# Kernel tuning notes

Measured on AMD Instinct MI355X. Metric: run time of the kernel, lower is better.

Reference implementation:

```python
"""One inference step of a hybrid flow-matching backbone (DEPTH layers, shared weights) for two request groups.

Trunk: post-norm DeepNorm residual x <- LayerNorm(ALPHA*x + (1+gate)*W_out(mixer(x*(1+scale)+shift))), with adaLN shift/scale/gate from SiLU(cond) @ w_mod[i] + b_mod[i].
  even layers: one combined input projection split between a bidirectional Mamba-2 SSD mixer (A; 16 heads x 64, 4 B/C groups, d_state 128, centred width-3 depthwise conv on x/B/C, SiLU output gate + gated RMSNorm) and a short gated convolution mixer (B; y = Bg * conv3(Cg * h) * SiLU(g)); outputs concatenated into one output projection.
  odd layers: multi-scale pooling mixer (C; 4 channel groups, centred mean over 2/4/8/16 positions minus token, per-group linear, per-channel scale, SiLU gate path).
Context tokens are modulated by c_ctx and read only context; latent tokens are modulated by c, carry a fixed 2-D sin-cos grid position embedding and read the context only through the SSD scan states (each direction's latent scan starts from that direction's final context state).

Inputs:
  x_prompt  (BATCH, SEQ, D_MODEL)          context tokens of new requests
  x_sample  (DEC_BATCH, DEC_SEQ, D_MODEL)  noisy latent tokens (grid GRID_W wide)
  state_ssd (DEC_BATCH, N_EVEN, 2, N_HEADS_A, HEADDIM, D_STATE)  cached final context SSD states [layer, direction]
  c (DEC_BATCH, D_MODEL), c_ctx (D_MODEL,), then weights.
Outputs (tuple):
  y_prompt      (BATCH, SEQ, D_MODEL)
  y_sample      (DEC_BATCH, DEC_SEQ, D_MODEL)
  new_state_ssd (BATCH, N_EVEN, 2, N_HEADS_A, HEADDIM, D_STATE)
"""
import math
import jax, jax.numpy as jnp
from jax import lax

D_MODEL = 1024
BATCH = 16
SEQ = 256
DEPTH = 4
DEC_BATCH = 8
DEC_SEQ = 1024

GRID_W = 64
N_EVEN = (DEPTH + 1) // 2
N_ODD = DEPTH // 2
D_A = D_MODEL
HEADDIM = 64
N_HEADS_A = D_A // HEADDIM
N_GROUPS_A = 4
D_STATE = 128
CONV_A = 3
CHUNK = 128
XBC_A = D_A + 2 * N_GROUPS_A * D_STATE
D_B = D_MODEL
CONV_B = 3
D_C = 2 * D_MODEL
POOL_WINDOWS = (2, 4, 8, 16)
N_POOL = len(POOL_WINDOWS)
D_POOL_GRP = D_C // N_POOL
SPLIT_EVEN = (D_A, D_A + XBC_A, D_A + XBC_A + N_HEADS_A, D_A + XBC_A + 2 * N_HEADS_A,
              D_A + XBC_A + 2 * N_HEADS_A + D_B, D_A + XBC_A + 2 * N_HEADS_A + 2 * D_B,
              D_A + XBC_A + 2 * N_HEADS_A + 3 * D_B)
IN_EVEN = D_A + XBC_A + 2 * N_HEADS_A + 4 * D_B
IN_ODD = 2 * D_C
ALPHA = (2 * DEPTH) ** 0.25
BETA = (8 * DEPTH) ** -0.25
LN_EPS = 1e-5
RMS_EPS = 1e-5
POS_BASE = 10000.0


f32 = jnp.float32


def layer_norm(x, g, b):
    xf = x.astype(f32)
    mu = jnp.mean(xf, axis=-1, keepdims=True)
    var = jnp.mean(jnp.square(xf - mu), axis=-1, keepdims=True)
    return ((xf - mu) * lax.rsqrt(var + LN_EPS) * g.astype(f32) + b.astype(f32)).astype(x.dtype)


def rms_norm(x, g):
    xf = x.astype(f32)
    return xf * lax.rsqrt(jnp.mean(jnp.square(xf), axis=-1, keepdims=True) + RMS_EPS) * g.astype(f32)


def dwconv_centred(x, w):
    K = w.shape[0]
    p = K // 2
    L = x.shape[1]
    xp = jnp.pad(x, ((0, 0), (p, p), (0, 0)))
    return sum(xp[:, k:k + L] * w[k] for k in range(K))


def pos_embed_2d(L, dim):
    rows = L // GRID_W
    t = jnp.arange(rows * GRID_W)
    r = (t // GRID_W).astype(f32)
    col = (t % GRID_W).astype(f32)
    nf = dim // 4
    omega = 1.0 / (POS_BASE ** (jnp.arange(nf, dtype=f32) / nf))

    def emb(pos):
        a = pos[:, None] * omega[None, :]
        return jnp.concatenate([jnp.sin(a), jnp.cos(a)], axis=-1)

    return jnp.concatenate([emb(r), emb(col)], axis=-1)


def ssd_chunked(x, dt, A, bm, cm, h0):
    b, L, H, P = x.shape
    G, N = bm.shape[2], bm.shape[3]
    R = H // G
    Q = CHUNK
    nc = L // Q
    x = x.reshape(b, nc, Q, G, R, P)
    dt = dt.reshape(b, nc, Q, G, R)
    bm = bm.reshape(b, nc, Q, G, N)
    cm = cm.reshape(b, nc, Q, G, N)
    a_cum = jnp.cumsum(dt * A.reshape(G, R), axis=2)
    lower = jnp.tril(jnp.ones((Q, Q), dtype=bool))[None, None, :, :, None, None]
    seg = a_cum[:, :, :, None] - a_cum[:, :, None, :]
    decay = jnp.exp(jnp.where(lower, seg, -jnp.inf))
    xdt = x * dt[..., None]
    cb = jnp.einsum('bcign,bcjgn->bcijg', cm, bm)
    y_diag = jnp.einsum('bcijgr,bcjgrp->bcigrp', cb[..., None] * decay, xdt)
    decay_end = jnp.exp(a_cum[:, :, -1:] - a_cum)
    chunk_states = jnp.einsum('bcjgn,bcjgrp->bcgrpn', bm, decay_end[..., None] * xdt)
    chunk_decay = jnp.exp(a_cum[:, :, -1])

    def step(h, inp):
        s, d = inp
        return h * d[..., None, None] + s, h

    h_last, h_starts = lax.scan(step, h0.astype(f32).reshape(b, G, R, P, N),
                                (jnp.moveaxis(chunk_states, 1, 0), jnp.moveaxis(chunk_decay, 1, 0)))
    h_starts = jnp.moveaxis(h_starts, 0, 1)
    y_off = jnp.einsum('bcign,bcgrpn->bcigrp', cm, h_starts) * jnp.exp(a_cum)[..., None]
    return (y_diag + y_off).reshape(b, L, H, P), h_last.reshape(b, H, P, N)


def ssd_mixer(z, xbc, dtf, dtb, conv_w, conv_b, a_log, dt_bias, d_skip, norm_g, h0_f, h0_b):
    Bsz, L, _ = z.shape
    xbc = jax.nn.silu(dwconv_centred(xbc, conv_w) + conv_b)
    xs, bm, cm = jnp.split(xbc, [D_A, D_A + N_GROUPS_A * D_STATE], axis=-1)
    xs = xs.reshape(Bsz, L, N_HEADS_A, HEADDIM).astype(f32)
    bm = bm.reshape(Bsz, L, N_GROUPS_A, D_STATE).astype(f32)
    cm = cm.reshape(Bsz, L, N_GROUPS_A, D_STATE).astype(f32)
    A = -jnp.exp(a_log.astype(f32))
    dt = jax.nn.softplus(jnp.stack([dtf, dtb], 0).astype(f32) + dt_bias.astype(f32)[:, None, None, :])
    y_f, h_f = ssd_chunked(xs, dt[0], A[0], bm, cm, h0_f)
    y_b, h_b = ssd_chunked(xs[:, ::-1], dt[1][:, ::-1], A[1], bm[:, ::-1], cm[:, ::-1], h0_b)
    y = y_f + y_b[:, ::-1] + d_skip.astype(f32)[:, None] * xs
    y = y.reshape(Bsz, L, D_A) * jax.nn.silu(z.astype(f32))
    return rms_norm(y, norm_g).astype(z.dtype), h_f, h_b


def multiscale_pool(v):
    L = v.shape[1]
    vf = v.astype(f32)
    cs = jnp.pad(jnp.cumsum(vf, axis=1), ((0, 0), (1, 0), (0, 0)))
    t = jnp.arange(L)
    outs = []
    for k, w in enumerate(POOL_WINDOWS):
        lo = jnp.clip(t - w // 2, 0, L)
        hi = jnp.clip(t + w - w // 2, 0, L)
        sl = slice(k * D_POOL_GRP, (k + 1) * D_POOL_GRP)
        seg = cs[:, :, sl]
        cnt = (hi - lo).astype(f32)[None, :, None]
        outs.append((seg[:, hi] - seg[:, lo]) / cnt - vf[:, :, sl])
    return jnp.concatenate(outs, axis=-1).astype(v.dtype)


def trunk(x, cvec, h0, w_mod, b_mod, ln_g, ln_b, w_in_even, conv_a_w, conv_a_b, a_log, dt_bias,
          d_skip, norm_a_g, conv_b_w, w_out_even, w_in_odd, w_pool, pool_scale, w_out_odd):
    Bsz, L, _ = x.shape
    states = []
    for i in range(DEPTH):
        j = i // 2
        mod = jnp.dot(jax.nn.silu(cvec), w_mod[i]) + b_mod[i]
        shift, scale, gate = jnp.split(mod[:, None, :], 3, axis=-1)
        u = x * (1 + scale) + shift
        if i % 2 == 0:
            proj = u @ w_in_even[j]
            z, xbc, dtf, dtb, g, bg, cg, h_in = jnp.split(proj, SPLIT_EVEN, axis=-1)
            y_a, h_f, h_b = ssd_mixer(z, xbc, dtf, dtb, conv_a_w[j], conv_a_b[j], a_log[j], dt_bias[j],
                                      d_skip[j], norm_a_g[j], h0[:, j, 0], h0[:, j, 1])
            y_b = bg * dwconv_centred(cg * h_in, conv_b_w[j]) * jax.nn.silu(g)
            y = jnp.concatenate([y_a, y_b], axis=-1) @ w_out_even[j]
            states.append(jnp.stack([h_f, h_b], axis=1).astype(h0.dtype))
        else:
            v, g = jnp.split(u @ w_in_odd[j], 2, axis=-1)
            p = multiscale_pool(v).reshape(Bsz, L, N_POOL, D_POOL_GRP)
            p = jnp.einsum('blkc,kcd->blkd', p, w_pool[j]).reshape(Bsz, L, D_C) * pool_scale[j]
            y = (p * jax.nn.silu(g)) @ w_out_odd[j]
        x = layer_norm(ALPHA * x + (1 + gate) * y, ln_g[i], ln_b[i])
    return x, jnp.stack(states, axis=1)


def setup_inputs(seed: int = 0) -> dict:
    key = jax.random.key(seed)
    ks = jax.random.split(key, 24)
    D = D_MODEL
    nrm = jax.random.normal
    dt0 = jnp.exp(jax.random.uniform(ks[11], (N_EVEN, 2, N_HEADS_A), minval=math.log(1e-3), maxval=math.log(1e-1)))
    return {
        'x_prompt': nrm(ks[0], (BATCH, SEQ, D), f32),
        'x_sample': nrm(ks[1], (DEC_BATCH, DEC_SEQ, D), f32),
        'state_ssd': 0.1 * nrm(ks[2], (DEC_BATCH, N_EVEN, 2, N_HEADS_A, HEADDIM, D_STATE), f32),
        'c': nrm(ks[3], (DEC_BATCH, D), f32),
        'c_ctx': nrm(ks[4], (D,), f32),
        'w_mod': 0.5 * D ** -0.5 * nrm(ks[5], (DEPTH, D, 3 * D), f32),
        'b_mod': 0.01 * nrm(ks[6], (DEPTH, 3 * D), f32),
        'ln_g': 1.0 + 0.02 * nrm(ks[7], (DEPTH, D), f32),
        'ln_b': 0.02 * nrm(ks[8], (DEPTH, D), f32),
        'w_in_even': D ** -0.5 * nrm(ks[9], (N_EVEN, D, IN_EVEN), f32),
        'conv_a_w': CONV_A ** -0.5 * nrm(ks[10], (N_EVEN, CONV_A, XBC_A), f32),
        'conv_a_b': 0.02 * nrm(ks[12], (N_EVEN, XBC_A), f32),
        'a_log': jnp.log(jax.random.uniform(ks[13], (N_EVEN, 2, N_HEADS_A), minval=1.0, maxval=16.0)),
        'dt_bias': dt0 + jnp.log(-jnp.expm1(-dt0)),
        'd_skip': 1.0 + 0.1 * nrm(ks[14], (N_EVEN, N_HEADS_A), f32),
        'norm_a_g': 1.0 + 0.02 * nrm(ks[15], (N_EVEN, D_A), f32),
        'conv_b_w': CONV_B ** -0.5 * nrm(ks[16], (N_EVEN, CONV_B, D_B), f32),
        'w_out_even': BETA * (D_A + D_B) ** -0.5 * nrm(ks[17], (N_EVEN, D_A + D_B, D), f32),
        'w_in_odd': D ** -0.5 * nrm(ks[18], (N_ODD, D, IN_ODD), f32),
        'w_pool': D_POOL_GRP ** -0.5 * nrm(ks[19], (N_ODD, N_POOL, D_POOL_GRP, D_POOL_GRP), f32),
        'pool_scale': 1.0 + 0.1 * nrm(ks[20], (N_ODD, D_C), f32),
        'w_out_odd': BETA * D_C ** -0.5 * nrm(ks[21], (N_ODD, D_C, D), f32),
    }


def reference(x_prompt, x_sample, state_ssd, c, c_ctx, w_mod, b_mod, ln_g, ln_b, w_in_even, conv_a_w,
              conv_a_b, a_log, dt_bias, d_skip, norm_a_g, conv_b_w, w_out_even, w_in_odd, w_pool,
              pool_scale, w_out_odd):
    h0_ctx = jnp.zeros((x_prompt.shape[0], N_EVEN, 2, N_HEADS_A, HEADDIM, D_STATE), dtype=x_prompt.dtype)
    y_prompt, new_state_ssd = trunk(x_prompt, c_ctx[None, :], h0_ctx, w_mod, b_mod, ln_g, ln_b, w_in_even,
                                    conv_a_w, conv_a_b, a_log, dt_bias, d_skip, norm_a_g, conv_b_w,
                                    w_out_even, w_in_odd, w_pool, pool_scale, w_out_odd)
    L = x_sample.shape[1]
    xs = x_sample + pos_embed_2d(L, x_sample.shape[2]).astype(x_sample.dtype)[None]
    y_sample, _ = trunk(xs, c, state_ssd, w_mod, b_mod, ln_g, ln_b, w_in_even, conv_a_w, conv_a_b,
                        a_log, dt_bias, d_skip, norm_a_g, conv_b_w, w_out_even, w_in_odd, w_pool,
                        pool_scale, w_out_odd)
    return (y_prompt, y_sample, new_state_ssd)
```

## Files before the change

kernel.hip:

```cpp
#include <hip/hip_runtime.h>
#include <cstdint>
#include <cstdio>

typedef unsigned short bf16_t;
typedef short bf16x8 __attribute__((ext_vector_type(8)));
typedef float f32x4 __attribute__((ext_vector_type(4)));
typedef unsigned u32x4 __attribute__((ext_vector_type(4)));
typedef unsigned u32x2 __attribute__((ext_vector_type(2)));

constexpr int D = 1024, NCTX_B = 16, LCTX = 256, NSMP_B = 8, LSMP = 1024;
constexpr int NCTX = NCTX_B * LCTX;
constexpr int NTOK = NCTX + NSMP_B * LSMP;
constexpr int NH = 16, HD = 64, NG = 4, DS = 128;
constexpr int IN_EVEN = 7200, NEV = 7424;
constexpr int PLD = 5120;
constexpr int PC_Z = 0, PC_GT = 1024, PC_XBC = 2048, PC_CH = 4096;
constexpr int VLD = 4096;
constexpr int NBI = 9;
constexpr float ALPHA = 1.6817928305074290f;
constexpr float LN_EPS = 1e-5f, RMS_EPS = 1e-5f;

constexpr size_t MiB = 1u << 20;
constexpr size_t WS_CTL = 0;
constexpr size_t WS_MOD = 1 * MiB;
constexpr size_t WS_DT = 2 * MiB;
constexpr size_t WS_SSQ = 4 * MiB;
constexpr size_t WS_WIE = 5 * MiB;
constexpr size_t WS_WOE = 34 * MiB;
constexpr size_t WS_WIO = 42 * MiB;
constexpr size_t WS_WOO = 58 * MiB;
constexpr size_t WS_WPT = 66 * MiB;
constexpr size_t WS_WNAT = 70 * MiB;
constexpr size_t WS_U = 78 * MiB;
constexpr size_t WS_P = 102 * MiB;
constexpr size_t WS_END = 222 * MiB;

__device__ __forceinline__ unsigned f2bf(float f) { unsigned u = __builtin_bit_cast(unsigned, f); return (u + 0x7fffu + ((u >> 16) & 1u)) >> 16; }
__device__ __forceinline__ unsigned pk2(float lo, float hi) { return f2bf(lo) | (f2bf(hi) << 16); }
__device__ __forceinline__ float bf2f(unsigned short h) { return __builtin_bit_cast(float, (unsigned)h << 16); }
__device__ __forceinline__ float bflo(unsigned w) { return __builtin_bit_cast(float, w << 16); }
__device__ __forceinline__ float bfhi(unsigned w) { return __builtin_bit_cast(float, w & 0xffff0000u); }
__device__ __forceinline__ float siluf(float x) { return x / (1.f + __expf(-x)); }
__device__ __forceinline__ float softplusf(float x) { return x > 20.f ? x : log1pf(__expf(x)); }
__device__ __forceinline__ int row_bi(int row) { return row < NCTX ? 0 : 1 + ((row - NCTX) >> 10); }

__device__ __forceinline__ int ie_srccol(int n) {
    if (n < 1024) return n;
    if (n < 3072) return n;
    if (n < 7168) { const int t = (n - 3072) >> 8, x = (n - 3072) & 255;
        const int q = ((x >> 7) << 1) | ((x >> 4) & 1), ch = (((x >> 5) & 3) << 4) | (x & 15);
        return 3104 + 1024 * q + 64 * t + ch; }
    if (n < 7200) return 3072 + (n - 7168);
    return -1;
}

__global__ void __launch_bounds__(256) k_transpose(const float* __restrict__ src, int lds_, int K, bf16_t* __restrict__ dst, int mode, int coff) {
    __shared__ float tile[64][33];
    const int k0 = blockIdx.x * 64, n0 = blockIdx.y * 32, t = threadIdx.x;
    { const int nl = t & 31, n = n0 + nl; const int sc = mode == 1 ? ie_srccol(n) : n + coff;
#pragma unroll
      for (int i = 0; i < 8; ++i) { const int kl = (t >> 5) + 8 * i; tile[kl][nl] = sc >= 0 ? src[(size_t)(k0 + kl) * lds_ + sc] : 0.f; } }
    __syncthreads();
    { const int c = t & 7, nl = t >> 3; u32x4 o;
      o.x = pk2(tile[8 * c + 0][nl], tile[8 * c + 1][nl]); o.y = pk2(tile[8 * c + 2][nl], tile[8 * c + 3][nl]);
      o.z = pk2(tile[8 * c + 4][nl], tile[8 * c + 5][nl]); o.w = pk2(tile[8 * c + 6][nl], tile[8 * c + 7][nl]);
      *(u32x4*)(dst + (size_t)(n0 + nl) * K + k0 + 8 * c) = o; }
}
__global__ void __launch_bounds__(256) k_convert(const float* __restrict__ src, int scols, bf16_t* __restrict__ dst, int dcols, int rows) {
    const size_t i = (size_t)blockIdx.x * 256 + threadIdx.x; const size_t n4 = (size_t)rows * dcols / 4; if (i >= n4) return;
    const int r = (int)(i / (dcols / 4)), c = (int)(i % (dcols / 4)) * 4; const f32x4 v = *(const f32x4*)(src + (size_t)r * scols + c);
    u32x2 o; o.x = pk2(v[0], v[1]); o.y = pk2(v[2], v[3]); *(u32x2*)(dst + (size_t)r * dcols + c) = o;
}
__global__ void __launch_bounds__(512) k_mod(const float* __restrict__ c, const float* __restrict__ cctx, const float* __restrict__ wmod, const float* __restrict__ bmod, float* __restrict__ mod) {
    __shared__ float sc[NBI][1024]; __shared__ float red[8][NBI][64];
    const int l = blockIdx.y, n = blockIdx.x * 64 + (threadIdx.x & 63), w = threadIdx.x >> 6;
    for (int i = threadIdx.x; i < NBI * 1024; i += 512) { const int bi = i >> 10, k = i & 1023; const float v = bi == 0 ? cctx[k] : c[(bi - 1) * 1024 + k]; sc[bi][k] = siluf(v); }
    __syncthreads();
    float acc[NBI];
#pragma unroll
    for (int b = 0; b < NBI; ++b) acc[b] = 0.f;
    const float* wp = wmod + (size_t)l * 1024 * 3072 + n;
    for (int k = w * 128; k < w * 128 + 128; ++k) { const float wv = wp[(size_t)k * 3072];
#pragma unroll
        for (int b = 0; b < NBI; ++b) acc[b] += sc[b][k] * wv; }
#pragma unroll
    for (int b = 0; b < NBI; ++b) red[w][b][threadIdx.x & 63] = acc[b];
    __syncthreads();
    for (int i = threadIdx.x; i < NBI * 64; i += 512) { const int b = i >> 6, nl = i & 63; float s = 0.f;
#pragma unroll
        for (int ww = 0; ww < 8; ++ww) s += red[ww][b][nl];
        const int nn = blockIdx.x * 64 + nl; mod[((size_t)l * NBI + b) * 3072 + nn] = s + bmod[l * 3072 + nn]; }
}
__global__ void __launch_bounds__(256) k_xinit(const float* __restrict__ xp, const float* __restrict__ xs, const float* __restrict__ mod, float* __restrict__ X, bf16_t* __restrict__ U) {
    const int row = blockIdx.x, c0 = threadIdx.x * 4; f32x4 v;
    if (row < NCTX) v = *(const f32x4*)(xp + (size_t)row * D + c0);
    else { v = *(const f32x4*)(xs + (size_t)(row - NCTX) * D + c0); const int t = (row - NCTX) & 1023; const float pr = (float)(t >> 6), pc = (float)(t & 63);
#pragma unroll
        for (int e = 0; e < 4; ++e) { const int cc = c0 + e, k = cc & 255, sel = cc >> 8; const float om = 1.0f / powf(10000.0f, (float)k / 256.0f); const float a = ((sel & 2) ? pc : pr) * om; v[e] += (sel & 1) ? cosf(a) : sinf(a); } }
    *(f32x4*)(X + (size_t)row * D + c0) = v;
    const float* m = mod + (size_t)row_bi(row) * 3072; const f32x4 sh = *(const f32x4*)(m + c0), scl = *(const f32x4*)(m + 1024 + c0);
    u32x2 o; o.x = pk2(v[0] * (1.f + scl[0]) + sh[0], v[1] * (1.f + scl[1]) + sh[1]); o.y = pk2(v[2] * (1.f + scl[2]) + sh[2], v[3] * (1.f + scl[3]) + sh[3]);
    *(u32x2*)(U + (size_t)row * D + c0) = o;
}

enum { EPI_INEVEN = 0, EPI_BF16 = 1, EPI_COMPOSE = 2 };
struct GemmArgs { const bf16_t* A; const bf16_t* Bt; bf16_t* O; float* DT; const float* rs; int lda, ldb, K, ldo; };
template <int EPI>
__global__ void __launch_bounds__(256) k_gemm(GemmArgs g) {
    const int lane = threadIdx.x & 63, w = threadIdx.x >> 6, fr = lane & 15, fq = lane >> 4;
    const int row = blockIdx.y * 64 + w * 16 + fr, col0 = blockIdx.x * 256;
    f32x4 acc[16];
#pragma unroll
    for (int i = 0; i < 16; ++i) acc[i] = (f32x4){0.f, 0.f, 0.f, 0.f};
    const bf16_t* ap = g.A + (size_t)row * g.lda + fq * 8; const bf16_t* bp = g.Bt + (size_t)(col0 + fr) * g.ldb + fq * 8;
    for (int k = 0; k < g.K; k += 32) {
        const bf16x8 a = *(const bf16x8*)(ap + k);
#pragma unroll
        for (int nt = 0; nt < 16; ++nt) { const bf16x8 b = *(const bf16x8*)(bp + (size_t)nt * 16 * g.ldb + k); acc[nt] = __builtin_amdgcn_mfma_f32_16x16x32_bf16(b, a, acc[nt], 0, 0, 0); }
    }
    if (EPI == EPI_BF16 || EPI == EPI_COMPOSE) {
        const float s = EPI == EPI_COMPOSE ? g.rs[row] : 1.f;
#pragma unroll
        for (int nt = 0; nt < 16; ++nt) { u32x2 o; o.x = pk2(acc[nt][0] * s, acc[nt][1] * s); o.y = pk2(acc[nt][2] * s, acc[nt][3] * s); *(u32x2*)(g.O + (size_t)row * g.ldo + col0 + 16 * nt + 4 * fq) = o; }
    } else {
        const int pn = blockIdx.x; bf16_t* prow = g.O + (size_t)row * PLD;
        if (pn < 12) { const int cb = pn < 4 ? PC_Z + 256 * pn : PC_XBC + 256 * (pn - 4);
#pragma unroll
            for (int nt = 0; nt < 16; ++nt) { u32x2 o; o.x = pk2(acc[nt][0], acc[nt][1]); o.y = pk2(acc[nt][2], acc[nt][3]); *(u32x2*)(prow + cb + 16 * nt + 4 * fq) = o; }
        } else if (pn < 28) { const int kt = pn - 12;
#pragma unroll
            for (int c4 = 0; c4 < 4; ++c4) { const f32x4 gv = acc[2 * c4], bg = acc[2 * c4 + 1], cg = acc[8 + 2 * c4], hv = acc[9 + 2 * c4]; const int ch = 64 * kt + 16 * c4 + 4 * fq;
                u32x2 o; o.x = pk2(bg[0] * siluf(gv[0]), bg[1] * siluf(gv[1])); o.y = pk2(bg[2] * siluf(gv[2]), bg[3] * siluf(gv[3])); *(u32x2*)(prow + PC_GT + ch) = o;
                u32x2 m; m.x = pk2(cg[0] * hv[0], cg[1] * hv[1]); m.y = pk2(cg[2] * hv[2], cg[3] * hv[3]); *(u32x2*)(prow + PC_CH + ch) = m; }
        } else {
#pragma unroll
            for (int nt = 0; nt < 2; ++nt) *(f32x4*)(g.DT + (size_t)row * 32 + 16 * nt + 4 * fq) = acc[nt];
        }
    }
}

struct OutArgs { const bf16_t* A; const bf16_t* Bt; const float* ssq; float* X; bf16_t* U; const float* mod; const float* modn; const float* lng; const float* lnb; int lda, pad; };
template <bool EVEN>
__global__ void __launch_bounds__(256) k_outproj(OutArgs g) {
    __shared__ float red[2][4][16];
    const int lane = threadIdx.x & 63, w = threadIdx.x >> 6, fr = lane & 15, fq = lane >> 4;
    const int row = blockIdx.x * 16 + fr, col0 = w * 256;
    f32x4 acc[16];
#pragma unroll
    for (int i = 0; i < 16; ++i) acc[i] = (f32x4){0.f, 0.f, 0.f, 0.f};
    float rr = 1.f;
    if (EVEN) { float s = 0.f;
#pragma unroll
        for (int h = 0; h < 16; ++h) s += g.ssq[(size_t)row * 16 + h];
        rr = 1.0f / sqrtf(s * (1.0f / 1024.0f) + RMS_EPS); }
    const bf16_t* ap = g.A + (size_t)row * g.lda + fq * 8; const bf16_t* bp = g.Bt + (size_t)(col0 + fr) * 2048 + fq * 8;
    for (int k = 0; k < 2048; k += 32) {
        if (EVEN && k == 1024) {
#pragma unroll
            for (int nt = 0; nt < 16; ++nt) acc[nt] = acc[nt] * rr; }
        const bf16x8 a = *(const bf16x8*)(ap + k);
#pragma unroll
        for (int nt = 0; nt < 16; ++nt) { const bf16x8 b = *(const bf16x8*)(bp + (size_t)nt * 16 * 2048 + k); acc[nt] = __builtin_amdgcn_mfma_f32_16x16x32_bf16(b, a, acc[nt], 0, 0, 0); }
    }
    const int bi = row_bi(row); const float* md = g.mod + (size_t)bi * 3072; float* xr = g.X + (size_t)row * D;
    float s = 0.f;
#pragma unroll
    for (int nt = 0; nt < 16; ++nt) { const int c = col0 + 16 * nt + 4 * fq; const f32x4 xv = *(const f32x4*)(xr + c), gt = *(const f32x4*)(md + 2048 + c);
        acc[nt] = ALPHA * xv + (1.f + gt) * acc[nt]; s += (acc[nt][0] + acc[nt][1]) + (acc[nt][2] + acc[nt][3]); }
    s += __shfl_xor(s, 16); s += __shfl_xor(s, 32);
    if (fq == 0) red[0][w][fr] = s;
    __syncthreads();
    const float mean = (red[0][0][fr] + red[0][1][fr] + red[0][2][fr] + red[0][3][fr]) * (1.0f / 1024.0f);
    float q = 0.f;
#pragma unroll
    for (int nt = 0; nt < 16; ++nt) { const f32x4 d = acc[nt] - mean; q += (d[0] * d[0] + d[1] * d[1]) + (d[2] * d[2] + d[3] * d[3]); }
    q += __shfl_xor(q, 16); q += __shfl_xor(q, 32);
    if (fq == 0) red[1][w][fr] = q;
    __syncthreads();
    const float rstd = 1.0f / sqrtf((red[1][0][fr] + red[1][1][fr] + red[1][2][fr] + red[1][3][fr]) * (1.0f / 1024.0f) + LN_EPS);
    const float* mn = g.modn ? g.modn + (size_t)bi * 3072 : nullptr;
#pragma unroll
    for (int nt = 0; nt < 16; ++nt) { const int c = col0 + 16 * nt + 4 * fq; const f32x4 gg = *(const f32x4*)(g.lng + c), bb = *(const f32x4*)(g.lnb + c);
        const f32x4 o = (acc[nt] - mean) * rstd * gg + bb; *(f32x4*)(xr + c) = o;
        if (mn) { const f32x4 sh = *(const f32x4*)(mn + c), sc = *(const f32x4*)(mn + 1024 + c); const f32x4 u = o * (1.f + sc) + sh; u32x2 ub; ub.x = pk2(u[0], u[1]); ub.y = pk2(u[2], u[3]); *(u32x2*)(g.U + (size_t)row * D + c) = ub; } }
}

struct SsdArgs { bf16_t* P; const float* DT; bf16_t* stash; float* ssq; const float* state_in; float* state_out; const float* convw; const float* convb; const float* alog; const float* dtb; const float* dsk; const float* ng; int j, pad; };
__global__ void __launch_bounds__(256) k_ssd(SsdArgs g) {
    __shared__ float sx[32][64], sB[32][128], sC[32][128], sy[32][64], sdt[32];
    const int tid = threadIdx.x, h = blockIdx.x & 15, ba = blockIdx.x >> 4, grp = h >> 2;
    const bool ctx = ba < NCTX_B; const int L = ctx ? LCTX : LSMP, rbase = ctx ? ba * LCTX : NCTX + (ba - NCTX_B) * LSMP;
    const int p = tid >> 2, nq = tid & 3;
    for (int dir = 0; dir < 2; ++dir) {
        const float A = -__expf(g.alog[(g.j * 2 + dir) * 16 + h]), dbias = g.dtb[(g.j * 2 + dir) * 16 + h], dsk = g.dsk[g.j * 16 + h];
        float hs[32];
        if (ctx) {
#pragma unroll
            for (int n = 0; n < 32; ++n) hs[n] = 0.f;
        } else { const float* sp = g.state_in + ((((size_t)(ba - NCTX_B) * 2 + g.j) * 2 + dir) * 16 + h) * (64 * 128) + p * 128 + nq * 32;
#pragma unroll
            for (int n = 0; n < 32; ++n) hs[n] = sp[n]; }
        for (int blk = 0; blk < L / 32; ++blk) {
            const int t0 = dir == 0 ? blk * 32 : L - 32 - blk * 32;
            __syncthreads();
            for (int i = tid; i < 32 * 320; i += 256) { const int r = i / 320, cc = i % 320; const int t = t0 + r;
                const int xc = cc < 64 ? h * 64 + cc : (cc < 192 ? 1024 + grp * 128 + (cc - 64) : 1536 + grp * 128 + (cc - 192));
                float a = g.convb[g.j * 2048 + xc];
#pragma unroll
                for (int k = 0; k < 3; ++k) { const int tt = t - 1 + k; if (tt >= 0 && tt < L) a += g.convw[(g.j * 3 + k) * 2048 + xc] * bf2f(g.P[(size_t)(rbase + tt) * PLD + PC_XBC + xc]); }
                a = siluf(a);
                if (cc < 64) sx[r][cc] = a; else if (cc < 192) sB[r][cc - 64] = a; else sC[r][cc - 192] = a; }
            if (tid < 32) sdt[tid] = softplusf(g.DT[(size_t)(rbase + t0 + tid) * 32 + dir * 16 + h] + dbias);
            __syncthreads();
            for (int s = 0; s < 32; ++s) { const int r = dir == 0 ? s : 31 - s; const float dtv = sdt[r], da = __expf(dtv * A), xd = dtv * sx[r][p]; float y = 0.f;
#pragma unroll
                for (int n = 0; n < 32; ++n) { hs[n] = hs[n] * da + xd * sB[r][nq * 32 + n]; y += sC[r][nq * 32 + n] * hs[n]; }
                y += __shfl_xor(y, 1); y += __shfl_xor(y, 2);
                if (nq == 0) sy[r][p] = y; }
            __syncthreads();
            if (dir == 0) { for (int i = tid; i < 32 * 64; i += 256) { const int r = i >> 6, pp = i & 63; g.stash[(size_t)(rbase + t0 + r) * D + h * 64 + pp] = (bf16_t)f2bf(sy[r][pp] + dsk * sx[r][pp]); } }
            else {
                for (int i = tid; i < 32 * 64; i += 256) { const int r = i >> 6, pp = i & 63; const size_t row = rbase + t0 + r;
                    const float y = sy[r][pp] + bf2f(g.stash[row * D + h * 64 + pp]); const float z = bf2f(g.P[row * PLD + PC_Z + h * 64 + pp]); sy[r][pp] = y * siluf(z); }
                __syncthreads();
                if (tid < 32) { float s2 = 0.f; for (int pp = 0; pp < 64; ++pp) s2 += sy[tid][pp] * sy[tid][pp]; g.ssq[(size_t)(rbase + t0 + tid) * 16 + h] = s2; }
                for (int i = tid; i < 32 * 64; i += 256) { const int r = i >> 6, pp = i & 63; g.P[(size_t)(rbase + t0 + r) * PLD + PC_Z + h * 64 + pp] = (bf16_t)f2bf(sy[r][pp] * g.ng[g.j * 1024 + h * 64 + pp]); }
            }
        }
        if (ctx) { float* sp = g.state_out + ((((size_t)ba * 2 + g.j) * 2 + dir) * 16 + h) * (64 * 128) + p * 128 + nq * 32;
#pragma unroll
            for (int n = 0; n < 32; ++n) sp[n] = hs[n]; }
    }
}
__global__ void __launch_bounds__(256) k_mixb(bf16_t* __restrict__ P, const float* __restrict__ cw, int j) {
    const int row = blockIdx.x, c0 = threadIdx.x * 4; const bool ctx = row < NCTX; const int t = ctx ? (row & 255) : ((row - NCTX) & 1023), L = ctx ? LCTX : LSMP;
    float a[4] = {0.f, 0.f, 0.f, 0.f};
#pragma unroll
    for (int k = 0; k < 3; ++k) { const int tt = t - 1 + k; if (tt < 0 || tt >= L) continue; const u32x2 v = *(const u32x2*)(P + (size_t)(row - 1 + k) * PLD + PC_CH + c0); const f32x4 wv = *(const f32x4*)(cw + (size_t)(j * 3 + k) * 1024 + c0);
        a[0] += wv[0] * bflo(v.x); a[1] += wv[1] * bfhi(v.x); a[2] += wv[2] * bflo(v.y); a[3] += wv[3] * bfhi(v.y); }
    bf16_t* gp = P + (size_t)row * PLD + PC_GT + c0; const u32x2 gv = *(const u32x2*)gp; u32x2 o; o.x = pk2(bflo(gv.x) * a[0], bfhi(gv.x) * a[1]); o.y = pk2(bflo(gv.y) * a[2], bfhi(gv.y) * a[3]); *(u32x2*)gp = o;
}
__global__ void __launch_bounds__(256) k_pool(bf16_t* __restrict__ V) {
    const int row = blockIdx.x, c0 = threadIdx.x * 8; const bool ctx = row < NCTX; const int t = ctx ? (row & 255) : ((row - NCTX) & 1023), L = ctx ? LCTX : LSMP;
    const int w = 2 << (c0 >> 9); int lo = t - w / 2, hi = t + w - w / 2; lo = lo < 0 ? 0 : lo; hi = hi > L ? L : hi;
    float s[8] = {0.f, 0.f, 0.f, 0.f, 0.f, 0.f, 0.f, 0.f};
    for (int tt = lo; tt < hi; ++tt) { const u32x4 v = *(const u32x4*)(V + (size_t)(row - t + tt) * VLD + c0);
        s[0] += bflo(v.x); s[1] += bfhi(v.x); s[2] += bflo(v.y); s[3] += bfhi(v.y); s[4] += bflo(v.z); s[5] += bfhi(v.z); s[6] += bflo(v.w); s[7] += bfhi(v.w); }
    const float inv = 1.0f / (float)(hi - lo); const u32x4 v = *(const u32x4*)(V + (size_t)row * VLD + c0); bf16_t* gp = V + (size_t)row * VLD + 2048 + c0; const u32x4 gv = *(const u32x4*)gp;
    const float vv[8] = {bflo(v.x), bfhi(v.x), bflo(v.y), bfhi(v.y), bflo(v.z), bfhi(v.z), bflo(v.w), bfhi(v.w)};
    const float gg[8] = {bflo(gv.x), bfhi(gv.x), bflo(gv.y), bfhi(gv.y), bflo(gv.z), bfhi(gv.z), bflo(gv.w), bfhi(gv.w)};
    float o[8];
#pragma unroll
    for (int e = 0; e < 8; ++e) o[e] = (s[e] * inv - vv[e]) * siluf(gg[e]);
    u32x4 ov; ov.x = pk2(o[0], o[1]); ov.y = pk2(o[2], o[3]); ov.z = pk2(o[4], o[5]); ov.w = pk2(o[6], o[7]); *(u32x4*)gp = ov;
}

extern "C" void kernel_launch(void* const* d_in, const int* in_sizes, int n_in, void* d_out, int out_size, void* d_ws, size_t ws_size, hipStream_t stream) {
    if (n_in != 22 || ws_size < WS_END) { fprintf(stderr, "kernel_launch: unexpected n_in %d / ws_size %zu\n", n_in, ws_size); return; }
    const float* x_prompt = (const float*)d_in[0]; const float* x_sample = (const float*)d_in[1]; const float* state_ssd = (const float*)d_in[2];
    const float* c = (const float*)d_in[3]; const float* c_ctx = (const float*)d_in[4]; const float* w_mod = (const float*)d_in[5]; const float* b_mod = (const float*)d_in[6];
    const float* ln_g = (const float*)d_in[7]; const float* ln_b = (const float*)d_in[8]; const float* w_in_even = (const float*)d_in[9];
    const float* conv_a_w = (const float*)d_in[10]; const float* conv_a_b = (const float*)d_in[11]; const float* a_log = (const float*)d_in[12]; const float* dt_bias = (const float*)d_in[13];
    const float* d_skip = (const float*)d_in[14]; const float* norm_a_g = (const float*)d_in[15]; const float* conv_b_w = (const float*)d_in[16]; const float* w_out_even = (const float*)d_in[17];
    const float* w_in_odd = (const float*)d_in[18]; const float* w_pool = (const float*)d_in[19]; const float* pool_scale = (const float*)d_in[20]; const float* w_out_odd = (const float*)d_in[21];
    unsigned char* ws = (unsigned char*)d_ws; float* X = (float*)d_out; float* state_out = X + (size_t)NTOK * D;
    float* MOD = (float*)(ws + WS_MOD); float* DT = (float*)(ws + WS_DT); float* SSQ = (float*)(ws + WS_SSQ);
    bf16_t* WIE = (bf16_t*)(ws + WS_WIE); bf16_t* WOE = (bf16_t*)(ws + WS_WOE); bf16_t* WIO = (bf16_t*)(ws + WS_WIO); bf16_t* WOO = (bf16_t*)(ws + WS_WOO);
    bf16_t* WPT = (bf16_t*)(ws + WS_WPT); bf16_t* WNAT = (bf16_t*)(ws + WS_WNAT); bf16_t* U = (bf16_t*)(ws + WS_U); bf16_t* P = (bf16_t*)(ws + WS_P);

    for (int j = 0; j < 2; ++j) {
        k_transpose<<<dim3(1024 / 64, NEV / 32), 256, 0, stream>>>(w_in_even + (size_t)j * 1024 * IN_EVEN, IN_EVEN, 1024, WIE + (size_t)j * NEV * 1024, 1, 0);
        k_transpose<<<dim3(2048 / 64, 1024 / 32), 256, 0, stream>>>(w_out_even + (size_t)j * 2048 * 1024, 1024, 2048, WOE + (size_t)j * 1024 * 2048, 0, 0);
        k_transpose<<<dim3(1024 / 64, 2048 / 32), 256, 0, stream>>>(w_in_odd + (size_t)j * 1024 * 4096, 4096, 1024, WIO + (size_t)j * 4096 * 1024 + (size_t)2048 * 1024, 0, 2048);
        k_transpose<<<dim3(2048 / 64, 1024 / 32), 256, 0, stream>>>(w_out_odd + (size_t)j * 2048 * 1024, 1024, 2048, WOO + (size_t)j * 1024 * 2048, 0, 0);
        for (int k = 0; k < 4; ++k) k_transpose<<<dim3(512 / 64, 512 / 32), 256, 0, stream>>>(w_pool + (size_t)(j * 4 + k) * 512 * 512, 512, 512, WPT + (size_t)(j * 4 + k) * 512 * 512, 0, 0);
        k_convert<<<(1024 * 2048 / 4 + 255) / 256, 256, 0, stream>>>(w_in_odd + (size_t)j * 1024 * 4096, 4096, WNAT + (size_t)j * 1024 * 2048, 2048, 1024);
    }
    k_mod<<<dim3(48, 4), 512, 0, stream>>>(c, c_ctx, w_mod, b_mod, MOD);
    k_xinit<<<NTOK, 256, 0, stream>>>(x_prompt, x_sample, MOD, X, U);
    for (int j = 0; j < 2; ++j) for (int k = 0; k < 4; ++k) {
        GemmArgs g{WPT + (size_t)(j * 4 + k) * 512 * 512, WNAT + (size_t)j * 1024 * 2048 + 512 * k, WIO + (size_t)j * 4096 * 1024 + (size_t)512 * k * 1024, nullptr, pool_scale + j * 2048 + 512 * k, 512, 2048, 512, 1024};
        k_gemm<EPI_COMPOSE><<<dim3(1024 / 256, 512 / 64), 256, 0, stream>>>(g);
    }
    for (int i = 0; i < 4; ++i) {
        const int j = i >> 1; const float* modi = MOD + (size_t)i * NBI * 3072; const float* modn = i < 3 ? MOD + (size_t)(i + 1) * NBI * 3072 : nullptr;
        if ((i & 1) == 0) {
            GemmArgs g{U, WIE + (size_t)j * NEV * 1024, P, DT, nullptr, 1024, 1024, 1024, PLD};
            k_gemm<EPI_INEVEN><<<dim3(NEV / 256, NTOK / 64), 256, 0, stream>>>(g);
            SsdArgs s{P, DT, U, SSQ, state_ssd, state_out, conv_a_w, conv_a_b, a_log, dt_bias, d_skip, norm_a_g, j, 0};
            k_ssd<<<(NCTX_B + NSMP_B) * 16, 256, 0, stream>>>(s);
            k_mixb<<<NTOK, 256, 0, stream>>>(P, conv_b_w, j);
            OutArgs o{P, WOE + (size_t)j * 1024 * 2048, SSQ, X, U, modi, modn, ln_g + i * 1024, ln_b + i * 1024, PLD, 0};
            k_outproj<true><<<NTOK / 16, 256, 0, stream>>>(o);
        } else {
            GemmArgs g{U, WIO + (size_t)j * 4096 * 1024, P, nullptr, nullptr, 1024, 1024, 1024, VLD};
            k_gemm<EPI_BF16><<<dim3(4096 / 256, NTOK / 64), 256, 0, stream>>>(g);
            k_pool<<<NTOK, 256, 0, stream>>>(P);
            OutArgs o{P + 2048, WOO + (size_t)j * 1024 * 2048, nullptr, X, U, modi, modn, ln_g + i * 1024, ln_b + i * 1024, VLD, 0};
            k_outproj<false><<<NTOK / 16, 256, 0, stream>>>(o);
        }
    }
}
```

Baseline: 13.56 ms.

## Fuse all stages into one persistent megakernel with XCD-hierarchical grid barriers

Replaces the sequence of separate kernel launches with one persistent kernel sized to the CU count. Weight transposes, modulation, input init and each layer's GEMM, SSD, mixer and out-projection become phases in that kernel, separated by a software grid barrier that syncs first within each XCD and then across XCDs. GEMM tiles grow to 128 rows and are distributed round-robin. This removes launch gaps and tail effects, but every phase now runs with only one 512-thread block per CU, barriers add spin cost, and LDS is fixed at 144 KiB.

```diff
diff --git a/kernel.hip b/kernel.hip
--- a/kernel.hip
+++ b/kernel.hip
@@ -54,61 +54,150 @@
     return -1;
 }
 
-__global__ void __launch_bounds__(256) k_transpose(const float* __restrict__ src, int lds_, int K, bf16_t* __restrict__ dst, int mode, int coff) {
-    __shared__ float tile[64][33];
-    const int k0 = blockIdx.x * 64, n0 = blockIdx.y * 32, t = threadIdx.x;
-    { const int nl = t & 31, n = n0 + nl; const int sc = mode == 1 ? ie_srccol(n) : n + coff;
-#pragma unroll
-      for (int i = 0; i < 8; ++i) { const int kl = (t >> 5) + 8 * i; tile[kl][nl] = sc >= 0 ? src[(size_t)(k0 + kl) * lds_ + sc] : 0.f; } }
+
+#define LAS __attribute__((address_space(3)))
+#define LDS_WAIT() asm volatile("s_waitcnt lgkmcnt(0)" ::: "memory")
+constexpr int NTHR = 512;
+constexpr int LDS_PHASE = 131072, LDSCTL_OFF = LDS_PHASE, MISC_OFF = LDSCTL_OFF + 320, LDS_BYTES = 147456;
+constexpr size_t CTL_ZERO_BYTES = 64 * 1024;
+constexpr int CW_BAR = 4096;
+
+#define XB_TMO      128
+#define XB_XCNT(j)  (256  + 64 * (j))
+#define XB_XSUB(j)  (1280 + 64 * (j))
+#define XB_XGEN(j)  (2304 + 64 * (j))
+#define XB_TOP      3328
+#define XB_TOPGEN   3392
+#define XCD_BAR_WORDS 3456
+#define XB_SPIN_CAP (1u << 22)
+__device__ __forceinline__ unsigned xb_ld(unsigned* p)              { return __hip_atomic_load(p, __ATOMIC_RELAXED, __HIP_MEMORY_SCOPE_AGENT); }
+__device__ __forceinline__ unsigned xb_add(unsigned* p, unsigned v) { return __hip_atomic_fetch_add(p, v, __ATOMIC_RELAXED, __HIP_MEMORY_SCOPE_AGENT); }
+__device__ __forceinline__ unsigned xb_xcc_id() { return (unsigned)__builtin_amdgcn_s_getreg((3 << 11) | 20) & 0xFu; }
+#define XB_SPIN(cond, bar) do { unsigned _sp = 0; while (cond) { __builtin_amdgcn_s_sleep(1); \
+    if ((++_sp & 255u) == 0u) { if (xb_ld(&(bar)[XB_TMO])) break; if (_sp > XB_SPIN_CAP) { atomicAdd(&(bar)[XB_TMO], 1u); break; } } } } while (0)
+struct XcdBarrier { unsigned* bar; unsigned x; volatile LAS unsigned* st; };
+__device__ __forceinline__ XcdBarrier xcd_barrier_post(unsigned* bar, volatile LAS unsigned* st) {
+    XcdBarrier b; b.bar = bar; b.x = xb_xcc_id(); b.st = st;
+    if (threadIdx.x == 0) (void)xb_add(&bar[XB_XCNT(b.x)], 1u);
+    return b;
+}
+__device__ __forceinline__ void xcd_barrier_complete(unsigned* bar, unsigned x, unsigned& nloc, unsigned& nx) {
+    const unsigned G = gridDim.x * gridDim.y * gridDim.z;
+    unsigned sum, cnt, mine, sp = 0u;
+    for (;;) {
+        sum = 0u; cnt = 0u; mine = 0u;
+#pragma unroll
+        for (unsigned j = 0; j < 16; ++j) { const unsigned c = xb_ld(&bar[XB_XCNT(j)]); sum += c; cnt += (c > 0u) ? 1u : 0u; mine = (j == x) ? c : mine; }
+        if (sum == G) break;
+        __builtin_amdgcn_s_sleep(1);
+        if ((++sp & 255u) == 0u) { if (xb_ld(&bar[XB_TMO])) break; if (sp > XB_SPIN_CAP) { atomicAdd(&bar[XB_TMO], 1u); break; } }
+    }
+    nloc = mine > 0u ? mine : 1u; nx = cnt > 0u ? cnt : 1u;
+}
+__device__ __forceinline__ void xcd_barrier(const XcdBarrier& b) {
+    asm volatile("s_waitcnt vmcnt(0)" ::: "memory");
     __syncthreads();
-    { const int c = t & 7, nl = t >> 3; u32x4 o;
-      o.x = pk2(tile[8 * c + 0][nl], tile[8 * c + 1][nl]); o.y = pk2(tile[8 * c + 2][nl], tile[8 * c + 3][nl]);
-      o.z = pk2(tile[8 * c + 4][nl], tile[8 * c + 5][nl]); o.w = pk2(tile[8 * c + 6][nl], tile[8 * c + 7][nl]);
-      *(u32x4*)(dst + (size_t)(n0 + nl) * K + k0 + 8 * c) = o; }
-}
-__global__ void __launch_bounds__(256) k_convert(const float* __restrict__ src, int scols, bf16_t* __restrict__ dst, int dcols, int rows) {
-    const size_t i = (size_t)blockIdx.x * 256 + threadIdx.x; const size_t n4 = (size_t)rows * dcols / 4; if (i >= n4) return;
-    const int r = (int)(i / (dcols / 4)), c = (int)(i % (dcols / 4)) * 4; const f32x4 v = *(const f32x4*)(src + (size_t)r * scols + c);
-    u32x2 o; o.x = pk2(v[0], v[1]); o.y = pk2(v[2], v[3]); *(u32x2*)(dst + (size_t)r * dcols + c) = o;
-}
-__global__ void __launch_bounds__(512) k_mod(const float* __restrict__ c, const float* __restrict__ cctx, const float* __restrict__ wmod, const float* __restrict__ bmod, float* __restrict__ mod) {
-    __shared__ float sc[NBI][1024]; __shared__ float red[8][NBI][64];
-    const int l = blockIdx.y, n = blockIdx.x * 64 + (threadIdx.x & 63), w = threadIdx.x >> 6;
-    for (int i = threadIdx.x; i < NBI * 1024; i += 512) { const int bi = i >> 10, k = i & 1023; const float v = bi == 0 ? cctx[k] : c[(bi - 1) * 1024 + k]; sc[bi][k] = siluf(v); }
+    if (threadIdx.x == 0) {
+        unsigned* bar = b.bar;
+        __builtin_amdgcn_s_waitcnt(0);
+        unsigned nloc = b.st[0], nx = b.st[1];
+        if (nloc == 0u) { xcd_barrier_complete(bar, b.x, nloc, nx); b.st[0] = nloc; b.st[1] = nx; }
+        const unsigned old = xb_add(&bar[XB_XSUB(b.x)], 1u);
+        const unsigned gen = old / nloc;
+        if (old + 1u == (gen + 1u) * nloc) {
+            __builtin_amdgcn_fence(__ATOMIC_RELEASE, "agent");
+            asm volatile("s_waitcnt vmcnt(0)" ::: "memory");
+            const unsigned og = xb_add(&bar[XB_TOP], 1u);
+            const unsigned tg = og / nx;
+            if (og + 1u == (tg + 1u) * nx) xb_add(&bar[XB_TOPGEN], 1u);
+            else XB_SPIN(xb_ld(&bar[XB_TOPGEN]) == tg, bar);
+            __builtin_amdgcn_fence(__ATOMIC_ACQUIRE, "agent");
+            xb_add(&bar[XB_XGEN(b.x)], 1u);
+            asm volatile("s_waitcnt vmcnt(0)" ::: "memory");
+        } else {
+            XB_SPIN(xb_ld(&bar[XB_XGEN(b.x)]) == gen, bar);
+            __builtin_amdgcn_fence(__ATOMIC_ACQUIRE, "agent");
+            asm volatile("s_waitcnt vmcnt(0)" ::: "memory");
+        }
+    }
     __syncthreads();
-    float acc[NBI];
-#pragma unroll
-    for (int b = 0; b < NBI; ++b) acc[b] = 0.f;
-    const float* wp = wmod + (size_t)l * 1024 * 3072 + n;
-    for (int k = w * 128; k < w * 128 + 128; ++k) { const float wv = wp[(size_t)k * 3072];
-#pragma unroll
-        for (int b = 0; b < NBI; ++b) acc[b] += sc[b][k] * wv; }
-#pragma unroll
-    for (int b = 0; b < NBI; ++b) red[w][b][threadIdx.x & 63] = acc[b];
+}
+
+__device__ __forceinline__ void tr_item(const float* __restrict__ src, int sld, int K, bf16_t* __restrict__ dst, int mode, int coff, int kb, int nb, float* scr, int lane) {
+    const int k0 = 64 * kb, n0 = 32 * nb; const int n = n0 + (lane & 31); const int sc = mode == 1 ? ie_srccol(n) : n + coff;
+#pragma unroll 8
+    for (int i = 0; i < 32; ++i) { const int kk = 2 * i + (lane >> 5); scr[kk * 33 + (lane & 31)] = sc >= 0 ? src[(size_t)(k0 + kk) * sld + sc] : 0.f; }
+    LDS_WAIT();
+    const int c = lane & 7;
+#pragma unroll
+    for (int j = 0; j < 4; ++j) { const int nl = (lane >> 3) + 8 * j; const float* s = scr + (8 * c) * 33 + nl;
+        u32x4 o; o.x = pk2(s[0 * 33], s[1 * 33]); o.y = pk2(s[2 * 33], s[3 * 33]); o.z = pk2(s[4 * 33], s[5 * 33]); o.w = pk2(s[6 * 33], s[7 * 33]);
+        *(u32x4*)(dst + (size_t)(n0 + nl) * K + k0 + 8 * c) = o; }
+    LDS_WAIT();
+}
+struct Ptrs {
+    const float *x_prompt, *x_sample, *state_ssd, *c, *c_ctx, *w_mod, *b_mod, *ln_g, *ln_b, *w_in_even, *conv_a_w, *conv_a_b, *a_log, *dt_bias, *d_skip, *norm_a_g, *conv_b_w, *w_out_even, *w_in_odd, *w_pool, *pool_scale, *w_out_odd;
+    float *X, *state_out, *MOD, *DT, *SSQ; bf16_t *WIE, *WOE, *WIO, *WOO, *WPT, *WNAT, *U, *P;
+};
+constexpr int TR_PER_J = 3712 + 3 * 1024 + 4 * 128, TR_ITEMS = 2 * TR_PER_J;
+__device__ __forceinline__ void phase0a(const Ptrs& q, unsigned char* lds) {
+    const int tid = threadIdx.x, lane = tid & 63, wave = tid >> 6, gw = blockIdx.x * 8 + wave, NGW = gridDim.x * 8;
+    float* scr = (float*)(lds + wave * 8704);
+    for (int it = gw; it < TR_ITEMS; it += NGW) {
+        const int j = it / TR_PER_J; int r = it % TR_PER_J;
+        if (r < 3712) { tr_item(q.w_in_even + (size_t)j * 1024 * IN_EVEN, IN_EVEN, 1024, q.WIE + (size_t)j * NEV * 1024, 1, 0, r / 232, r % 232, scr, lane); continue; } r -= 3712;
+        if (r < 1024) { tr_item(q.w_out_even + (size_t)j * 2048 * 1024, 1024, 2048, q.WOE + (size_t)j * 1024 * 2048, 0, 0, r / 32, r % 32, scr, lane); continue; } r -= 1024;
+        if (r < 1024) { tr_item(q.w_in_odd + (size_t)j * 1024 * 4096, 4096, 1024, q.WIO + (size_t)j * 4096 * 1024 + (size_t)2048 * 1024, 0, 2048, r / 64, r % 64, scr, lane); continue; } r -= 1024;
+        if (r < 1024) { tr_item(q.w_out_odd + (size_t)j * 2048 * 1024, 1024, 2048, q.WOO + (size_t)j * 1024 * 2048, 0, 0, r / 32, r % 32, scr, lane); continue; } r -= 1024;
+        { const int k = r >> 7; r &= 127; tr_item(q.w_pool + (size_t)(j * 4 + k) * 512 * 512, 512, 512, q.WPT + (size_t)(j * 4 + k) * 512 * 512, 0, 0, r / 16, r % 16, scr, lane); }
+    }
+    for (size_t i = (size_t)blockIdx.x * NTHR + tid; i < (size_t)2 * 1024 * 2048 / 4; i += (size_t)gridDim.x * NTHR) {
+        const int j = (int)(i >> 19), rr = (int)((i >> 9) & 1023), cc = (int)(i & 511) * 4; const f32x4 v = *(const f32x4*)(q.w_in_odd + ((size_t)j * 1024 + rr) * 4096 + cc);
+        u32x2 o; o.x = pk2(v[0], v[1]); o.y = pk2(v[2], v[3]); *(u32x2*)(q.WNAT + ((size_t)j * 1024 + rr) * 2048 + cc) = o; }
     __syncthreads();
-    for (int i = threadIdx.x; i < NBI * 64; i += 512) { const int b = i >> 6, nl = i & 63; float s = 0.f;
-#pragma unroll
-        for (int ww = 0; ww < 8; ++ww) s += red[ww][b][nl];
-        const int nn = blockIdx.x * 64 + nl; mod[((size_t)l * NBI + b) * 3072 + nn] = s + bmod[l * 3072 + nn]; }
-}
-__global__ void __launch_bounds__(256) k_xinit(const float* __restrict__ xp, const float* __restrict__ xs, const float* __restrict__ mod, float* __restrict__ X, bf16_t* __restrict__ U) {
-    const int row = blockIdx.x, c0 = threadIdx.x * 4; f32x4 v;
-    if (row < NCTX) v = *(const f32x4*)(xp + (size_t)row * D + c0);
-    else { v = *(const f32x4*)(xs + (size_t)(row - NCTX) * D + c0); const int t = (row - NCTX) & 1023; const float pr = (float)(t >> 6), pc = (float)(t & 63);
-#pragma unroll
-        for (int e = 0; e < 4; ++e) { const int cc = c0 + e, k = cc & 255, sel = cc >> 8; const float om = 1.0f / powf(10000.0f, (float)k / 256.0f); const float a = ((sel & 2) ? pc : pr) * om; v[e] += (sel & 1) ? cosf(a) : sinf(a); } }
-    *(f32x4*)(X + (size_t)row * D + c0) = v;
-    const float* m = mod + (size_t)row_bi(row) * 3072; const f32x4 sh = *(const f32x4*)(m + c0), scl = *(const f32x4*)(m + 1024 + c0);
-    u32x2 o; o.x = pk2(v[0] * (1.f + scl[0]) + sh[0], v[1] * (1.f + scl[1]) + sh[1]); o.y = pk2(v[2] * (1.f + scl[2]) + sh[2], v[3] * (1.f + scl[3]) + sh[3]);
-    *(u32x2*)(U + (size_t)row * D + c0) = o;
+    float (*sc)[1024] = (float (*)[1024])lds; float (*red)[NBI][64] = (float (*)[NBI][64])(lds + NBI * 1024 * 4);
+    for (int it = blockIdx.x; it < 192; it += gridDim.x) {
+        const int l = it / 48, nb = it % 48, n = nb * 64 + lane;
+        for (int i = tid; i < NBI * 1024; i += NTHR) { const int bi = i >> 10, k = i & 1023; const float v = bi == 0 ? q.c_ctx[k] : q.c[(bi - 1) * 1024 + k]; sc[bi][k] = siluf(v); }
+        __syncthreads();
+        float acc[NBI];
+#pragma unroll
+        for (int b = 0; b < NBI; ++b) acc[b] = 0.f;
+        const float* wp = q.w_mod + (size_t)l * 1024 * 3072 + n;
+        for (int k = wave * 128; k < wave * 128 + 128; ++k) { const float wv = wp[(size_t)k * 3072];
+#pragma unroll
+            for (int b = 0; b < NBI; ++b) acc[b] += sc[b][k] * wv; }
+#pragma unroll
+        for (int b = 0; b < NBI; ++b) red[wave][b][lane] = acc[b];
+        __syncthreads();
+        for (int i = tid; i < NBI * 64; i += NTHR) { const int b = i >> 6, nl = i & 63; float s = 0.f;
+#pragma unroll
+            for (int ww = 0; ww < 8; ++ww) s += red[ww][b][nl];
+            const int nn = nb * 64 + nl; q.MOD[((size_t)l * NBI + b) * 3072 + nn] = s + q.b_mod[l * 3072 + nn]; }
+        __syncthreads();
+    }
+}
+__device__ __forceinline__ void xinit_rows(const Ptrs& q) {
+    const int tid = threadIdx.x;
+    for (int vb = blockIdx.x; vb < NTOK / 2; vb += gridDim.x) {
+        const int row = 2 * vb + (tid >> 8), c0 = (tid & 255) * 4; f32x4 v;
+        if (row < NCTX) v = *(const f32x4*)(q.x_prompt + (size_t)row * D + c0);
+        else { v = *(const f32x4*)(q.x_sample + (size_t)(row - NCTX) * D + c0); const int t = (row - NCTX) & 1023; const float pr = (float)(t >> 6), pc = (float)(t & 63);
+#pragma unroll
+            for (int e = 0; e < 4; ++e) { const int cc = c0 + e, k = cc & 255, sel = cc >> 8; const float om = 1.0f / powf(10000.0f, (float)k / 256.0f); const float a = ((sel & 2) ? pc : pr) * om; v[e] += (sel & 1) ? cosf(a) : sinf(a); } }
+        *(f32x4*)(q.X + (size_t)row * D + c0) = v;
+        const float* m = q.MOD + (size_t)row_bi(row) * 3072; const f32x4 sh = *(const f32x4*)(m + c0), scl = *(const f32x4*)(m + 1024 + c0);
+        u32x2 o; o.x = pk2(v[0] * (1.f + scl[0]) + sh[0], v[1] * (1.f + scl[1]) + sh[1]); o.y = pk2(v[2] * (1.f + scl[2]) + sh[2], v[3] * (1.f + scl[3]) + sh[3]);
+        *(u32x2*)(q.U + (size_t)row * D + c0) = o;
+    }
 }
 
 enum { EPI_INEVEN = 0, EPI_BF16 = 1, EPI_COMPOSE = 2 };
 struct GemmArgs { const bf16_t* A; const bf16_t* Bt; bf16_t* O; float* DT; const float* rs; int lda, ldb, K, ldo; };
 template <int EPI>
-__global__ void __launch_bounds__(256) k_gemm(GemmArgs g) {
+__device__ __forceinline__ void gemm_tile(const GemmArgs& g, int pm, int pn) {
     const int lane = threadIdx.x & 63, w = threadIdx.x >> 6, fr = lane & 15, fq = lane >> 4;
-    const int row = blockIdx.y * 64 + w * 16 + fr, col0 = blockIdx.x * 256;
+    const int row = pm * 128 + w * 16 + fr, col0 = pn * 256;
     f32x4 acc[16];
 #pragma unroll
     for (int i = 0; i < 16; ++i) acc[i] = (f32x4){0.f, 0.f, 0.f, 0.f};
@@ -123,7 +212,7 @@
 #pragma unroll
         for (int nt = 0; nt < 16; ++nt) { u32x2 o; o.x = pk2(acc[nt][0] * s, acc[nt][1] * s); o.y = pk2(acc[nt][2] * s, acc[nt][3] * s); *(u32x2*)(g.O + (size_t)row * g.ldo + col0 + 16 * nt + 4 * fq) = o; }
     } else {
-        const int pn = blockIdx.x; bf16_t* prow = g.O + (size_t)row * PLD;
+        bf16_t* prow = g.O + (size_t)row * PLD;
         if (pn < 12) { const int cb = pn < 4 ? PC_Z + 256 * pn : PC_XBC + 256 * (pn - 4);
 #pragma unroll
             for (int nt = 0; nt < 16; ++nt) { u32x2 o; o.x = pk2(acc[nt][0], acc[nt][1]); o.y = pk2(acc[nt][2], acc[nt][3]); *(u32x2*)(prow + cb + 16 * nt + 4 * fq) = o; }
@@ -138,72 +227,81 @@
         }
     }
 }
+template <int EPI>
+__device__ __forceinline__ void gemm_simple_phase(const GemmArgs& g, int M, int N) {
+    const int nM = M / 128, nN = N / 256;
+    for (int t = blockIdx.x; t < nM * nN; t += gridDim.x) gemm_tile<EPI>(g, t / nN, t % nN);
+}
 
 struct OutArgs { const bf16_t* A; const bf16_t* Bt; const float* ssq; float* X; bf16_t* U; const float* mod; const float* modn; const float* lng; const float* lnb; int lda, pad; };
 template <bool EVEN>
-__global__ void __launch_bounds__(256) k_outproj(OutArgs g) {
-    __shared__ float red[2][4][16];
-    const int lane = threadIdx.x & 63, w = threadIdx.x >> 6, fr = lane & 15, fq = lane >> 4;
-    const int row = blockIdx.x * 16 + fr, col0 = w * 256;
-    f32x4 acc[16];
-#pragma unroll
-    for (int i = 0; i < 16; ++i) acc[i] = (f32x4){0.f, 0.f, 0.f, 0.f};
-    float rr = 1.f;
-    if (EVEN) { float s = 0.f;
-#pragma unroll
-        for (int h = 0; h < 16; ++h) s += g.ssq[(size_t)row * 16 + h];
-        rr = 1.0f / sqrtf(s * (1.0f / 1024.0f) + RMS_EPS); }
-    const bf16_t* ap = g.A + (size_t)row * g.lda + fq * 8; const bf16_t* bp = g.Bt + (size_t)(col0 + fr) * 2048 + fq * 8;
-    for (int k = 0; k < 2048; k += 32) {
-        if (EVEN && k == 1024) {
-#pragma unroll
-            for (int nt = 0; nt < 16; ++nt) acc[nt] = acc[nt] * rr; }
-        const bf16x8 a = *(const bf16x8*)(ap + k);
-#pragma unroll
-        for (int nt = 0; nt < 16; ++nt) { const bf16x8 b = *(const bf16x8*)(bp + (size_t)nt * 16 * 2048 + k); acc[nt] = __builtin_amdgcn_mfma_f32_16x16x32_bf16(b, a, acc[nt], 0, 0, 0); }
-    }
-    const int bi = row_bi(row); const float* md = g.mod + (size_t)bi * 3072; float* xr = g.X + (size_t)row * D;
-    float s = 0.f;
-#pragma unroll
-    for (int nt = 0; nt < 16; ++nt) { const int c = col0 + 16 * nt + 4 * fq; const f32x4 xv = *(const f32x4*)(xr + c), gt = *(const f32x4*)(md + 2048 + c);
-        acc[nt] = ALPHA * xv + (1.f + gt) * acc[nt]; s += (acc[nt][0] + acc[nt][1]) + (acc[nt][2] + acc[nt][3]); }
-    s += __shfl_xor(s, 16); s += __shfl_xor(s, 32);
-    if (fq == 0) red[0][w][fr] = s;
-    __syncthreads();
-    const float mean = (red[0][0][fr] + red[0][1][fr] + red[0][2][fr] + red[0][3][fr]) * (1.0f / 1024.0f);
-    float q = 0.f;
-#pragma unroll
-    for (int nt = 0; nt < 16; ++nt) { const f32x4 d = acc[nt] - mean; q += (d[0] * d[0] + d[1] * d[1]) + (d[2] * d[2] + d[3] * d[3]); }
-    q += __shfl_xor(q, 16); q += __shfl_xor(q, 32);
-    if (fq == 0) red[1][w][fr] = q;
-    __syncthreads();
-    const float rstd = 1.0f / sqrtf((red[1][0][fr] + red[1][1][fr] + red[1][2][fr] + red[1][3][fr]) * (1.0f / 1024.0f) + LN_EPS);
-    const float* mn = g.modn ? g.modn + (size_t)bi * 3072 : nullptr;
-#pragma unroll
-    for (int nt = 0; nt < 16; ++nt) { const int c = col0 + 16 * nt + 4 * fq; const f32x4 gg = *(const f32x4*)(g.lng + c), bb = *(const f32x4*)(g.lnb + c);
-        const f32x4 o = (acc[nt] - mean) * rstd * gg + bb; *(f32x4*)(xr + c) = o;
-        if (mn) { const f32x4 sh = *(const f32x4*)(mn + c), sc = *(const f32x4*)(mn + 1024 + c); const f32x4 u = o * (1.f + sc) + sh; u32x2 ub; ub.x = pk2(u[0], u[1]); ub.y = pk2(u[2], u[3]); *(u32x2*)(g.U + (size_t)row * D + c) = ub; } }
+__device__ __forceinline__ void outproj_simple_phase(const OutArgs& g, unsigned char* lds) {
+    float (*red)[2][4][16] = (float (*)[2][4][16])lds;
+    const int lane = threadIdx.x & 63, half = threadIdx.x >> 8, w = (threadIdx.x >> 6) & 3, fr = lane & 15, fq = lane >> 4;
+    for (int vb = blockIdx.x; vb < NTOK / 32; vb += gridDim.x) {
+        const int row = (2 * vb + half) * 16 + fr, col0 = w * 256;
+        f32x4 acc[16];
+#pragma unroll
+        for (int i = 0; i < 16; ++i) acc[i] = (f32x4){0.f, 0.f, 0.f, 0.f};
+        float rr = 1.f;
+        if (EVEN) { float s = 0.f;
+#pragma unroll
+            for (int h = 0; h < 16; ++h) s += g.ssq[(size_t)row * 16 + h];
+            rr = 1.0f / sqrtf(s * (1.0f / 1024.0f) + RMS_EPS); }
+        const bf16_t* ap = g.A + (size_t)row * g.lda + fq * 8; const bf16_t* bp = g.Bt + (size_t)(col0 + fr) * 2048 + fq * 8;
+        for (int k = 0; k < 2048; k += 32) {
+            if (EVEN && k == 1024) {
+#pragma unroll
+                for (int nt = 0; nt < 16; ++nt) acc[nt] = acc[nt] * rr; }
+            const bf16x8 a = *(const bf16x8*)(ap + k);
+#pragma unroll
+            for (int nt = 0; nt < 16; ++nt) { const bf16x8 b = *(const bf16x8*)(bp + (size_t)nt * 16 * 2048 + k); acc[nt] = __builtin_amdgcn_mfma_f32_16x16x32_bf16(b, a, acc[nt], 0, 0, 0); }
+        }
+        const int bi = row_bi(row); const float* md = g.mod + (size_t)bi * 3072; float* xr = g.X + (size_t)row * D;
+        float s = 0.f;
+#pragma unroll
+        for (int nt = 0; nt < 16; ++nt) { const int c = col0 + 16 * nt + 4 * fq; const f32x4 xv = *(const f32x4*)(xr + c), gt = *(const f32x4*)(md + 2048 + c);
+            acc[nt] = ALPHA * xv + (1.f + gt) * acc[nt]; s += (acc[nt][0] + acc[nt][1]) + (acc[nt][2] + acc[nt][3]); }
+        s += __shfl_xor(s, 16); s += __shfl_xor(s, 32);
+        __syncthreads();
+        if (fq == 0) red[half][0][w][fr] = s;
+        __syncthreads();
+        const float mean = (red[half][0][0][fr] + red[half][0][1][fr] + red[half][0][2][fr] + red[half][0][3][fr]) * (1.0f / 1024.0f);
+        float qv = 0.f;
+#pragma unroll
+        for (int nt = 0; nt < 16; ++nt) { const f32x4 d = acc[nt] - mean; qv += (d[0] * d[0] + d[1] * d[1]) + (d[2] * d[2] + d[3] * d[3]); }
+        qv += __shfl_xor(qv, 16); qv += __shfl_xor(qv, 32);
+        if (fq == 0) red[half][1][w][fr] = qv;
+        __syncthreads();
+        const float rstd = 1.0f / sqrtf((red[half][1][0][fr] + red[half][1][1][fr] + red[half][1][2][fr] + red[half][1][3][fr]) * (1.0f / 1024.0f) + LN_EPS);
+        const float* mn = g.modn ? g.modn + (size_t)bi * 3072 : nullptr;
+#pragma unroll
+        for (int nt = 0; nt < 16; ++nt) { const int c = col0 + 16 * nt + 4 * fq; const f32x4 gg = *(const f32x4*)(g.lng + c), bb = *(const f32x4*)(g.lnb + c);
+            const f32x4 o = (acc[nt] - mean) * rstd * gg + bb; *(f32x4*)(xr + c) = o;
+            if (mn) { const f32x4 sh = *(const f32x4*)(mn + c), scv = *(const f32x4*)(mn + 1024 + c); const f32x4 u = o * (1.f + scv) + sh; u32x2 ub; ub.x = pk2(u[0], u[1]); ub.y = pk2(u[2], u[3]); *(u32x2*)(g.U + (size_t)row * D + c) = ub; } }
+    }
 }
 
 struct SsdArgs { bf16_t* P; const float* DT; bf16_t* stash; float* ssq; const float* state_in; float* state_out; const float* convw; const float* convb; const float* alog; const float* dtb; const float* dsk; const float* ng; int j, pad; };
-__global__ void __launch_bounds__(256) k_ssd(SsdArgs g) {
-    __shared__ float sx[32][64], sB[32][128], sC[32][128], sy[32][64], sdt[32];
-    const int tid = threadIdx.x, h = blockIdx.x & 15, ba = blockIdx.x >> 4, grp = h >> 2;
+__device__ __forceinline__ void ssd_simple_item(const SsdArgs& g, unsigned char* lds, int item) {
+    float (*sx)[64] = (float (*)[64])lds; float (*sB)[128] = (float (*)[128])(lds + 8192); float (*sC)[128] = (float (*)[128])(lds + 8192 + 16384);
+    float (*sy)[64] = (float (*)[64])(lds + 8192 + 32768); float* sdt = (float*)(lds + 8192 + 32768 + 8192);
+    const int tid = threadIdx.x, h = item & 15, ba = item >> 4, grp = h >> 2;
     const bool ctx = ba < NCTX_B; const int L = ctx ? LCTX : LSMP, rbase = ctx ? ba * LCTX : NCTX + (ba - NCTX_B) * LSMP;
-    const int p = tid >> 2, nq = tid & 3;
+    const int p = tid >> 3, nq = tid & 7;
     for (int dir = 0; dir < 2; ++dir) {
         const float A = -__expf(g.alog[(g.j * 2 + dir) * 16 + h]), dbias = g.dtb[(g.j * 2 + dir) * 16 + h], dsk = g.dsk[g.j * 16 + h];
-        float hs[32];
+        float hs[16];
         if (ctx) {
 #pragma unroll
-            for (int n = 0; n < 32; ++n) hs[n] = 0.f;
-        } else { const float* sp = g.state_in + ((((size_t)(ba - NCTX_B) * 2 + g.j) * 2 + dir) * 16 + h) * (64 * 128) + p * 128 + nq * 32;
-#pragma unroll
-            for (int n = 0; n < 32; ++n) hs[n] = sp[n]; }
+            for (int n = 0; n < 16; ++n) hs[n] = 0.f;
+        } else { const float* sp = g.state_in + ((((size_t)(ba - NCTX_B) * 2 + g.j) * 2 + dir) * 16 + h) * (64 * 128) + p * 128 + nq * 16;
+#pragma unroll
+            for (int n = 0; n < 16; ++n) hs[n] = sp[n]; }
         for (int blk = 0; blk < L / 32; ++blk) {
             const int t0 = dir == 0 ? blk * 32 : L - 32 - blk * 32;
             __syncthreads();
-            for (int i = tid; i < 32 * 320; i += 256) { const int r = i / 320, cc = i % 320; const int t = t0 + r;
+            for (int i = tid; i < 32 * 320; i += NTHR) { const int r = i / 320, cc = i % 320; const int t = t0 + r;
                 const int xc = cc < 64 ? h * 64 + cc : (cc < 192 ? 1024 + grp * 128 + (cc - 64) : 1536 + grp * 128 + (cc - 192));
                 float a = g.convb[g.j * 2048 + xc];
 #pragma unroll
@@ -214,90 +312,114 @@
             __syncthreads();
             for (int s = 0; s < 32; ++s) { const int r = dir == 0 ? s : 31 - s; const float dtv = sdt[r], da = __expf(dtv * A), xd = dtv * sx[r][p]; float y = 0.f;
 #pragma unroll
-                for (int n = 0; n < 32; ++n) { hs[n] = hs[n] * da + xd * sB[r][nq * 32 + n]; y += sC[r][nq * 32 + n] * hs[n]; }
-                y += __shfl_xor(y, 1); y += __shfl_xor(y, 2);
+                for (int n = 0; n < 16; ++n) { hs[n] = hs[n] * da + xd * sB[r][nq * 16 + n]; y += sC[r][nq * 16 + n] * hs[n]; }
+                y += __shfl_xor(y, 1); y += __shfl_xor(y, 2); y += __shfl_xor(y, 4);
                 if (nq == 0) sy[r][p] = y; }
             __syncthreads();
-            if (dir == 0) { for (int i = tid; i < 32 * 64; i += 256) { const int r = i >> 6, pp = i & 63; g.stash[(size_t)(rbase + t0 + r) * D + h * 64 + pp] = (bf16_t)f2bf(sy[r][pp] + dsk * sx[r][pp]); } }
+            if (dir == 0) { for (int i = tid; i < 32 * 64; i += NTHR) { const int r = i >> 6, pp = i & 63; g.stash[(size_t)(rbase + t0 + r) * D + h * 64 + pp] = (bf16_t)f2bf(sy[r][pp] + dsk * sx[r][pp]); } }
             else {
-                for (int i = tid; i < 32 * 64; i += 256) { const int r = i >> 6, pp = i & 63; const size_t row = rbase + t0 + r;
+                for (int i = tid; i < 32 * 64; i += NTHR) { const int r = i >> 6, pp = i & 63; const size_t row = rbase + t0 + r;
                     const float y = sy[r][pp] + bf2f(g.stash[row * D + h * 64 + pp]); const float z = bf2f(g.P[row * PLD + PC_Z + h * 64 + pp]); sy[r][pp] = y * siluf(z); }
                 __syncthreads();
                 if (tid < 32) { float s2 = 0.f; for (int pp = 0; pp < 64; ++pp) s2 += sy[tid][pp] * sy[tid][pp]; g.ssq[(size_t)(rbase + t0 + tid) * 16 + h] = s2; }
-                for (int i = tid; i < 32 * 64; i += 256) { const int r = i >> 6, pp = i & 63; g.P[(size_t)(rbase + t0 + r) * PLD + PC_Z + h * 64 + pp] = (bf16_t)f2bf(sy[r][pp] * g.ng[g.j * 1024 + h * 64 + pp]); }
+                for (int i = tid; i < 32 * 64; i += NTHR) { const int r = i >> 6, pp = i & 63; g.P[(size_t)(rbase + t0 + r) * PLD + PC_Z + h * 64 + pp] = (bf16_t)f2bf(sy[r][pp] * g.ng[g.j * 1024 + h * 64 + pp]); }
             }
         }
-        if (ctx) { float* sp = g.state_out + ((((size_t)ba * 2 + g.j) * 2 + dir) * 16 + h) * (64 * 128) + p * 128 + nq * 32;
-#pragma unroll
-            for (int n = 0; n < 32; ++n) sp[n] = hs[n]; }
-    }
-}
-__global__ void __launch_bounds__(256) k_mixb(bf16_t* __restrict__ P, const float* __restrict__ cw, int j) {
-    const int row = blockIdx.x, c0 = threadIdx.x * 4; const bool ctx = row < NCTX; const int t = ctx ? (row & 255) : ((row - NCTX) & 1023), L = ctx ? LCTX : LSMP;
-    float a[4] = {0.f, 0.f, 0.f, 0.f};
-#pragma unroll
-    for (int k = 0; k < 3; ++k) { const int tt = t - 1 + k; if (tt < 0 || tt >= L) continue; const u32x2 v = *(const u32x2*)(P + (size_t)(row - 1 + k) * PLD + PC_CH + c0); const f32x4 wv = *(const f32x4*)(cw + (size_t)(j * 3 + k) * 1024 + c0);
-        a[0] += wv[0] * bflo(v.x); a[1] += wv[1] * bfhi(v.x); a[2] += wv[2] * bflo(v.y); a[3] += wv[3] * bfhi(v.y); }
-    bf16_t* gp = P + (size_t)row * PLD + PC_GT + c0; const u32x2 gv = *(const u32x2*)gp; u32x2 o; o.x = pk2(bflo(gv.x) * a[0], bfhi(gv.x) * a[1]); o.y = pk2(bflo(gv.y) * a[2], bfhi(gv.y) * a[3]); *(u32x2*)gp = o;
-}
-__global__ void __launch_bounds__(256) k_pool(bf16_t* __restrict__ V) {
-    const int row = blockIdx.x, c0 = threadIdx.x * 8; const bool ctx = row < NCTX; const int t = ctx ? (row & 255) : ((row - NCTX) & 1023), L = ctx ? LCTX : LSMP;
-    const int w = 2 << (c0 >> 9); int lo = t - w / 2, hi = t + w - w / 2; lo = lo < 0 ? 0 : lo; hi = hi > L ? L : hi;
-    float s[8] = {0.f, 0.f, 0.f, 0.f, 0.f, 0.f, 0.f, 0.f};
-    for (int tt = lo; tt < hi; ++tt) { const u32x4 v = *(const u32x4*)(V + (size_t)(row - t + tt) * VLD + c0);
-        s[0] += bflo(v.x); s[1] += bfhi(v.x); s[2] += bflo(v.y); s[3] += bfhi(v.y); s[4] += bflo(v.z); s[5] += bfhi(v.z); s[6] += bflo(v.w); s[7] += bfhi(v.w); }
-    const float inv = 1.0f / (float)(hi - lo); const u32x4 v = *(const u32x4*)(V + (size_t)row * VLD + c0); bf16_t* gp = V + (size_t)row * VLD + 2048 + c0; const u32x4 gv = *(const u32x4*)gp;
-    const float vv[8] = {bflo(v.x), bfhi(v.x), bflo(v.y), bfhi(v.y), bflo(v.z), bfhi(v.z), bflo(v.w), bfhi(v.w)};
-    const float gg[8] = {bflo(gv.x), bfhi(gv.x), bflo(gv.y), bfhi(gv.y), bflo(gv.z), bfhi(gv.z), bflo(gv.w), bfhi(gv.w)};
-    float o[8];
-#pragma unroll
-    for (int e = 0; e < 8; ++e) o[e] = (s[e] * inv - vv[e]) * siluf(gg[e]);
-    u32x4 ov; ov.x = pk2(o[0], o[1]); ov.y = pk2(o[2], o[3]); ov.z = pk2(o[4], o[5]); ov.w = pk2(o[6], o[7]); *(u32x4*)gp = ov;
+        if (ctx) { float* sp = g.state_out + ((((size_t)ba * 2 + g.j) * 2 + dir) * 16 + h) * (64 * 128) + p * 128 + nq * 16;
+#pragma unroll
+            for (int n = 0; n < 16; ++n) sp[n] = hs[n]; }
+    }
+    __syncthreads();
+}
+__device__ __forceinline__ void mixb_rows(bf16_t* __restrict__ P, const float* __restrict__ cw, int j) {
+    for (int vb = blockIdx.x; vb < NTOK / 2; vb += gridDim.x) {
+        const int row = 2 * vb + (threadIdx.x >> 8), c0 = (threadIdx.x & 255) * 4; const bool ctx = row < NCTX; const int t = ctx ? (row & 255) : ((row - NCTX) & 1023), L = ctx ? LCTX : LSMP;
+        float a[4] = {0.f, 0.f, 0.f, 0.f};
+#pragma unroll
+        for (int k = 0; k < 3; ++k) { const int tt = t - 1 + k; if (tt < 0 || tt >= L) continue; const u32x2 v = *(const u32x2*)(P + (size_t)(row - 1 + k) * PLD + PC_CH + c0); const f32x4 wv = *(const f32x4*)(cw + (size_t)(j * 3 + k) * 1024 + c0);
+            a[0] += wv[0] * bflo(v.x); a[1] += wv[1] * bfhi(v.x); a[2] += wv[2] * bflo(v.y); a[3] += wv[3] * bfhi(v.y); }
+        bf16_t* gp = P + (size_t)row * PLD + PC_GT + c0; const u32x2 gv = *(const u32x2*)gp; u32x2 o; o.x = pk2(bflo(gv.x) * a[0], bfhi(gv.x) * a[1]); o.y = pk2(bflo(gv.y) * a[2], bfhi(gv.y) * a[3]); *(u32x2*)gp = o;
+    }
+}
+__device__ __forceinline__ void pool_rows(bf16_t* __restrict__ V) {
+    for (int vb = blockIdx.x; vb < NTOK / 2; vb += gridDim.x) {
+        const int row = 2 * vb + (threadIdx.x >> 8), c0 = (threadIdx.x & 255) * 8; const bool ctx = row < NCTX; const int t = ctx ? (row & 255) : ((row - NCTX) & 1023), L = ctx ? LCTX : LSMP;
+        const int w = 2 << (c0 >> 9); int lo = t - w / 2, hi = t + w - w / 2; lo = lo < 0 ? 0 : lo; hi = hi > L ? L : hi;
+        float s[8] = {0.f, 0.f, 0.f, 0.f, 0.f, 0.f, 0.f, 0.f};
+        for (int tt = lo; tt < hi; ++tt) { const u32x4 v = *(const u32x4*)(V + (size_t)(row - t + tt) * VLD + c0);
+            s[0] += bflo(v.x); s[1] += bfhi(v.x); s[2] += bflo(v.y); s[3] += bfhi(v.y); s[4] += bflo(v.z); s[5] += bfhi(v.z); s[6] += bflo(v.w); s[7] += bfhi(v.w); }
+        const float inv = 1.0f / (float)(hi - lo); const u32x4 v = *(const u32x4*)(V + (size_t)row * VLD + c0); bf16_t* gp = V + (size_t)row * VLD + 2048 + c0; const u32x4 gv = *(const u32x4*)gp;
+        const float vv[8] = {bflo(v.x), bfhi(v.x), bflo(v.y), bfhi(v.y), bflo(v.z), bfhi(v.z), bflo(v.w), bfhi(v.w)};
+        const float gg[8] = {bflo(gv.x), bfhi(gv.x), bflo(gv.y), bfhi(gv.y), bflo(gv.z), bfhi(gv.z), bflo(gv.w), bfhi(gv.w)};
+        float o[8];
+#pragma unroll
+        for (int e = 0; e < 8; ++e) o[e] = (s[e] * inv - vv[e]) * siluf(gg[e]);
+        u32x4 ov; ov.x = pk2(o[0], o[1]); ov.y = pk2(o[2], o[3]); ov.z = pk2(o[4], o[5]); ov.w = pk2(o[6], o[7]); *(u32x4*)gp = ov;
+    }
+}
+
+struct Params { const float* in[22]; float* out; unsigned char* ws; };
+__global__ void __launch_bounds__(NTHR, 2) mega_fwd(Params prm) {
+    extern __shared__ __attribute__((aligned(16))) unsigned char lds[];
+    const int tid = threadIdx.x;
+    Ptrs q;
+    q.x_prompt = prm.in[0]; q.x_sample = prm.in[1]; q.state_ssd = prm.in[2]; q.c = prm.in[3]; q.c_ctx = prm.in[4]; q.w_mod = prm.in[5]; q.b_mod = prm.in[6]; q.ln_g = prm.in[7]; q.ln_b = prm.in[8];
+    q.w_in_even = prm.in[9]; q.conv_a_w = prm.in[10]; q.conv_a_b = prm.in[11]; q.a_log = prm.in[12]; q.dt_bias = prm.in[13]; q.d_skip = prm.in[14]; q.norm_a_g = prm.in[15]; q.conv_b_w = prm.in[16];
+    q.w_out_even = prm.in[17]; q.w_in_odd = prm.in[18]; q.w_pool = prm.in[19]; q.pool_scale = prm.in[20]; q.w_out_odd = prm.in[21];
+    unsigned char* ws = prm.ws; q.X = prm.out; q.state_out = prm.out + (size_t)NTOK * D;
+    q.MOD = (float*)(ws + WS_MOD); q.DT = (float*)(ws + WS_DT); q.SSQ = (float*)(ws + WS_SSQ);
+    q.WIE = (bf16_t*)(ws + WS_WIE); q.WOE = (bf16_t*)(ws + WS_WOE); q.WIO = (bf16_t*)(ws + WS_WIO); q.WOO = (bf16_t*)(ws + WS_WOO);
+    q.WPT = (bf16_t*)(ws + WS_WPT); q.WNAT = (bf16_t*)(ws + WS_WNAT); q.U = (bf16_t*)(ws + WS_U); q.P = (bf16_t*)(ws + WS_P);
+    for (int u = tid; u < (LDS_BYTES - LDSCTL_OFF) / 4; u += NTHR) ((LAS unsigned*)((LAS unsigned char*)lds + LDSCTL_OFF))[u] = 0u;
+    __syncthreads();
+    XcdBarrier bar = xcd_barrier_post((unsigned*)(ws + WS_CTL) + CW_BAR, (volatile LAS unsigned*)((LAS unsigned char*)lds + MISC_OFF) + 8);
+#define GRID_BAR() xcd_barrier(bar)
+
+    phase0a(q, lds);
+    GRID_BAR();
+    xinit_rows(q);
+    for (int t = blockIdx.x; t < 128; t += gridDim.x) {
+        const int jk = t >> 4, j = jk >> 2, k = jk & 3, tt = t & 15;
+        GemmArgs g{q.WPT + (size_t)jk * 512 * 512, q.WNAT + (size_t)j * 1024 * 2048 + 512 * k, q.WIO + (size_t)j * 4096 * 1024 + (size_t)512 * k * 1024, nullptr, q.pool_scale + j * 2048 + 512 * k, 512, 2048, 512, 1024};
+        gemm_tile<EPI_COMPOSE>(g, tt >> 2, tt & 3);
+    }
+    GRID_BAR();
+    for (int i = 0; i < 4; ++i) {
+        const int j = i >> 1; const float* modi = q.MOD + (size_t)i * NBI * 3072; const float* modn = i < 3 ? q.MOD + (size_t)(i + 1) * NBI * 3072 : nullptr;
+        if ((i & 1) == 0) {
+            { GemmArgs g{q.U, q.WIE + (size_t)j * NEV * 1024, q.P, q.DT, nullptr, 1024, 1024, 1024, PLD}; gemm_simple_phase<EPI_INEVEN>(g, NTOK, NEV); }
+            GRID_BAR();
+            { SsdArgs s{q.P, q.DT, q.U, q.SSQ, q.state_ssd, q.state_out, q.conv_a_w, q.conv_a_b, q.a_log, q.dt_bias, q.d_skip, q.norm_a_g, j, 0};
+              for (int it = blockIdx.x; it < 384; it += gridDim.x) { const int item = it < 128 ? 256 + it : it - 128; ssd_simple_item(s, lds, item); }
+              mixb_rows(q.P, q.conv_b_w, j); }
+            GRID_BAR();
+            { OutArgs o{q.P, q.WOE + (size_t)j * 1024 * 2048, q.SSQ, q.X, q.U, modi, modn, q.ln_g + i * 1024, q.ln_b + i * 1024, PLD, 0}; outproj_simple_phase<true>(o, lds); }
+        } else {
+            { GemmArgs g{q.U, q.WIO + (size_t)j * 4096 * 1024, q.P, nullptr, nullptr, 1024, 1024, 1024, VLD}; gemm_simple_phase<EPI_BF16>(g, NTOK, 4096); }
+            GRID_BAR();
+            pool_rows(q.P);
+            GRID_BAR();
+            { OutArgs o{q.P + 2048, q.WOO + (size_t)j * 1024 * 2048, nullptr, q.X, q.U, modi, modn, q.ln_g + i * 1024, q.ln_b + i * 1024, VLD, 0}; outproj_simple_phase<false>(o, lds); }
+        }
+        if (i < 3) GRID_BAR();
+    }
 }
 
 extern "C" void kernel_launch(void* const* d_in, const int* in_sizes, int n_in, void* d_out, int out_size, void* d_ws, size_t ws_size, hipStream_t stream) {
-    if (n_in != 22 || ws_size < WS_END) { fprintf(stderr, "kernel_launch: unexpected n_in %d / ws_size %zu\n", n_in, ws_size); return; }
-    const float* x_prompt = (const float*)d_in[0]; const float* x_sample = (const float*)d_in[1]; const float* state_ssd = (const float*)d_in[2];
-    const float* c = (const float*)d_in[3]; const float* c_ctx = (const float*)d_in[4]; const float* w_mod = (const float*)d_in[5]; const float* b_mod = (const float*)d_in[6];
-    const float* ln_g = (const float*)d_in[7]; const float* ln_b = (const float*)d_in[8]; const float* w_in_even = (const float*)d_in[9];
-    const float* conv_a_w = (const float*)d_in[10]; const float* conv_a_b = (const float*)d_in[11]; const float* a_log = (const float*)d_in[12]; const float* dt_bias = (const float*)d_in[13];
-    const float* d_skip = (const float*)d_in[14]; const float* norm_a_g = (const float*)d_in[15]; const float* conv_b_w = (const float*)d_in[16]; const float* w_out_even = (const float*)d_in[17];
-    const float* w_in_odd = (const float*)d_in[18]; const float* w_pool = (const float*)d_in[19]; const float* pool_scale = (const float*)d_in[20]; const float* w_out_odd = (const float*)d_in[21];
-    unsigned char* ws = (unsigned char*)d_ws; float* X = (float*)d_out; float* state_out = X + (size_t)NTOK * D;
-    float* MOD = (float*)(ws + WS_MOD); float* DT = (float*)(ws + WS_DT); float* SSQ = (float*)(ws + WS_SSQ);
-    bf16_t* WIE = (bf16_t*)(ws + WS_WIE); bf16_t* WOE = (bf16_t*)(ws + WS_WOE); bf16_t* WIO = (bf16_t*)(ws + WS_WIO); bf16_t* WOO = (bf16_t*)(ws + WS_WOO);
-    bf16_t* WPT = (bf16_t*)(ws + WS_WPT); bf16_t* WNAT = (bf16_t*)(ws + WS_WNAT); bf16_t* U = (bf16_t*)(ws + WS_U); bf16_t* P = (bf16_t*)(ws + WS_P);
-
-    for (int j = 0; j < 2; ++j) {
-        k_transpose<<<dim3(1024 / 64, NEV / 32), 256, 0, stream>>>(w_in_even + (size_t)j * 1024 * IN_EVEN, IN_EVEN, 1024, WIE + (size_t)j * NEV * 1024, 1, 0);
-        k_transpose<<<dim3(2048 / 64, 1024 / 32), 256, 0, stream>>>(w_out_even + (size_t)j * 2048 * 1024, 1024, 2048, WOE + (size_t)j * 1024 * 2048, 0, 0);
-        k_transpose<<<dim3(1024 / 64, 2048 / 32), 256, 0, stream>>>(w_in_odd + (size_t)j * 1024 * 4096, 4096, 1024, WIO + (size_t)j * 4096 * 1024 + (size_t)2048 * 1024, 0, 2048);
-        k_transpose<<<dim3(2048 / 64, 1024 / 32), 256, 0, stream>>>(w_out_odd + (size_t)j * 2048 * 1024, 1024, 2048, WOO + (size_t)j * 1024 * 2048, 0, 0);
-        for (int k = 0; k < 4; ++k) k_transpose<<<dim3(512 / 64, 512 / 32), 256, 0, stream>>>(w_pool + (size_t)(j * 4 + k) * 512 * 512, 512, 512, WPT + (size_t)(j * 4 + k) * 512 * 512, 0, 0);
-        k_convert<<<(1024 * 2048 / 4 + 255) / 256, 256, 0, stream>>>(w_in_odd + (size_t)j * 1024 * 4096, 4096, WNAT + (size_t)j * 1024 * 2048, 2048, 1024);
-    }
-    k_mod<<<dim3(48, 4), 512, 0, stream>>>(c, c_ctx, w_mod, b_mod, MOD);
-    k_xinit<<<NTOK, 256, 0, stream>>>(x_prompt, x_sample, MOD, X, U);
-    for (int j = 0; j < 2; ++j) for (int k = 0; k < 4; ++k) {
-        GemmArgs g{WPT + (size_t)(j * 4 + k) * 512 * 512, WNAT + (size_t)j * 1024 * 2048 + 512 * k, WIO + (size_t)j * 4096 * 1024 + (size_t)512 * k * 1024, nullptr, pool_scale + j * 2048 + 512 * k, 512, 2048, 512, 1024};
-        k_gemm<EPI_COMPOSE><<<dim3(1024 / 256, 512 / 64), 256, 0, stream>>>(g);
-    }
-    for (int i = 0; i < 4; ++i) {
-        const int j = i >> 1; const float* modi = MOD + (size_t)i * NBI * 3072; const float* modn = i < 3 ? MOD + (size_t)(i + 1) * NBI * 3072 : nullptr;
-        if ((i & 1) == 0) {
-            GemmArgs g{U, WIE + (size_t)j * NEV * 1024, P, DT, nullptr, 1024, 1024, 1024, PLD};
-            k_gemm<EPI_INEVEN><<<dim3(NEV / 256, NTOK / 64), 256, 0, stream>>>(g);
-            SsdArgs s{P, DT, U, SSQ, state_ssd, state_out, conv_a_w, conv_a_b, a_log, dt_bias, d_skip, norm_a_g, j, 0};
-            k_ssd<<<(NCTX_B + NSMP_B) * 16, 256, 0, stream>>>(s);
-            k_mixb<<<NTOK, 256, 0, stream>>>(P, conv_b_w, j);
-            OutArgs o{P, WOE + (size_t)j * 1024 * 2048, SSQ, X, U, modi, modn, ln_g + i * 1024, ln_b + i * 1024, PLD, 0};
-            k_outproj<true><<<NTOK / 16, 256, 0, stream>>>(o);
-        } else {
-            GemmArgs g{U, WIO + (size_t)j * 4096 * 1024, P, nullptr, nullptr, 1024, 1024, 1024, VLD};
-            k_gemm<EPI_BF16><<<dim3(4096 / 256, NTOK / 64), 256, 0, stream>>>(g);
-            k_pool<<<NTOK, 256, 0, stream>>>(P);
-            OutArgs o{P + 2048, WOO + (size_t)j * 1024 * 2048, nullptr, X, U, modi, modn, ln_g + i * 1024, ln_b + i * 1024, VLD, 0};
-            k_outproj<false><<<NTOK / 16, 256, 0, stream>>>(o);
-        }
-    }
-}
+    static int grid = 0;
+    if (grid == 0) {
+        if (n_in != 22 || ws_size < WS_END) { fprintf(stderr, "kernel_launch: unexpected n_in %d / ws_size %zu\n", n_in, ws_size); grid = -1; return; }
+        int dev = 0, cus = 0, per_cu = 0;
+        if (hipGetDevice(&dev) != hipSuccess || hipDeviceGetAttribute(&cus, hipDeviceAttributeMultiprocessorCount, dev) != hipSuccess) { grid = -1; return; }
+        if (hipFuncSetAttribute((const void*)mega_fwd, hipFuncAttributeMaxDynamicSharedMemorySize, LDS_BYTES) != hipSuccess) { fprintf(stderr, "kernel_launch: hipFuncSetAttribute failed\n"); grid = -1; return; }
+        if (hipOccupancyMaxActiveBlocksPerMultiprocessor(&per_cu, (const void*)mega_fwd, NTHR, LDS_BYTES) != hipSuccess || per_cu < 1) fprintf(stderr, "kernel_launch: occupancy query says %d\n", per_cu);
+        (void)hipGetLastError();
+        grid = cus;
+    }
+    if (grid < 0) return;
+    (void)hipMemsetAsync((char*)d_ws + WS_CTL, 0, CTL_ZERO_BYTES, stream);
+    Params prm{};
+    for (int i = 0; i < 22; ++i) prm.in[i] = (const float*)d_in[i];
+    prm.out = (float*)d_out; prm.ws = (unsigned char*)d_ws;
+    hipLaunchKernelGGL(mega_fwd, dim3(grid), dim3(NTHR), LDS_BYTES, stream, prm);
+}
```

New measurement: 13.44 ms. About the same (-0.9%).
